# Kernel tuning notes

Hardware: AMD Instinct MI355X
Metric: run time of the kernel (lower is better)

## Reference

```python
"""One inference step of a hybrid decoder trunk (DEPTH layers), run for a prompt group and a sample group with the same weights.

Layer (pre-RMSNorm, plain residual adds):
  h = x + 1/2 * SwiGLU_1(rms(x))                              # macaron half-step FFN before mixing
  u = rms(h); one combined projection u @ w_in -> columns partitioned into
      GLA {q,k,v,r, low-rank alpha}, retention {q,k,v,g}, branch gates {gate_gla, gate_ret}
  GLA branch: h_t = diag(alpha_t) h_{t-1} + k_t^T v_t, o_t = q_t h_t, alpha = sigmoid(.)^(1/16)
  retention branch: S_t = gamma_h S_{t-1} + k_t^T v_t, o_t = q_t S_t, rotary on q/k, gamma_h = 1 - 2^(-5-h)
  both: per-head RMS group norm, swish output gate, chunkwise-recurrent evaluation (exact per-token causality)
  merge: mix = sigmoid(gate_gla) * (o_gla @ w_out[:V_A]) + sigmoid(gate_ret) * (o_ret @ w_out[V_A:])
  h = h + mix; h = h + 1/2 * SwiGLU_2(rms(h))                  # macaron half-step FFN after mixing
  h = h + (p_i @ w_ple_proj) * sigmoid(rms(h) @ w_ple_gate)    # per-layer input embedding
final RMSNorm.

Inputs:  x_prompt (BATCH, SEQ, D_MODEL), x_sample (DEC_BATCH, DEC_SEQ, D_MODEL),
         state_gla (DEPTH, DEC_BATCH, N_HEADS_A, DK_A, DV_A), state_ret (DEPTH, DEC_BATCH, N_HEADS_R, DK_R, DV_R),
         p_prompt (DEPTH, BATCH, SEQ, D_PLE), p_sample (DEPTH, DEC_BATCH, DEC_SEQ, D_PLE), weights.
Outputs: (y_prompt (BATCH, SEQ, D_MODEL), y_sample (DEC_BATCH, DEC_SEQ, D_MODEL),
          new_state_gla_prompt (DEPTH, BATCH, N_HEADS_A, DK_A, DV_A), new_state_ret_prompt (DEPTH, BATCH, N_HEADS_R, DK_R, DV_R),
          new_state_gla_sample (DEPTH, DEC_BATCH, N_HEADS_A, DK_A, DV_A), new_state_ret_sample (DEPTH, DEC_BATCH, N_HEADS_R, DK_R, DV_R))
"""
import jax, jax.numpy as jnp
from jax import lax
import numpy as np

D_MODEL = 1024
BATCH = 8
SEQ = 2048
DEPTH = 1
DEC_BATCH = 128
DEC_SEQ = 4
PAST_LEN = 16384

N_HEADS_A = 4
DK_A = D_MODEL // 16
DV_A = D_MODEL // 8
LOW_RANK = 16
GATE_TAU = 16.0
N_HEADS_R = 4
DK_R = D_MODEL // 16
DV_R = D_MODEL // 8
ROPE_BASE = 10000.0
QK_A = N_HEADS_A * DK_A
V_A = N_HEADS_A * DV_A
QK_R = N_HEADS_R * DK_R
V_R = N_HEADS_R * DV_R
D_FF = ((8 * D_MODEL // 3) + 127) // 128 * 128
D_PLE = 256
CHUNK = 64
EPS = 1e-6
IN_SPLITS = (QK_A, QK_A, V_A, V_A, QK_R, QK_R, V_R, V_R, LOW_RANK, D_MODEL, D_MODEL)
IN_COLS = sum(IN_SPLITS)


def _split_points():
    return [int(c) for c in np.cumsum(IN_SPLITS)[:-1]]


def _ret_log_decay():
    h = jnp.arange(N_HEADS_R, dtype=jnp.float32)
    return jnp.log1p(-jnp.exp2(-5.0 - h))


def rmsnorm(x, w):
    xf = x.astype(jnp.float32)
    y = xf * lax.rsqrt(jnp.mean(xf * xf, axis=-1, keepdims=True) + EPS)
    return (y * w).astype(x.dtype)


def group_rmsnorm(o, w, dtype):
    B, T, H, dv = o.shape
    y = o * lax.rsqrt(jnp.mean(o * o, axis=-1, keepdims=True) + EPS)
    return (y * w.reshape(H, dv)).reshape(B, T, H * dv).astype(dtype)


def swiglu(x, w_in, w_out):
    a, b = jnp.split(x @ w_in, 2, axis=-1)
    return (jax.nn.silu(a) * b) @ w_out


def rotary(x, pos):
    d = x.shape[-1]
    half = d // 2
    freq = ROPE_BASE ** (-jnp.arange(half, dtype=jnp.float32) / half)
    ang = pos.astype(jnp.float32)[:, None] * freq[None, :]
    cos = jnp.cos(ang)[None, :, None, :]
    sin = jnp.sin(ang)[None, :, None, :]
    x1 = x[..., :half].astype(jnp.float32)
    x2 = x[..., half:].astype(jnp.float32)
    return jnp.concatenate([x1 * cos - x2 * sin, x1 * sin + x2 * cos], axis=-1).astype(x.dtype)


def gated_linear_scan(q, k, v, log_decay, s0, chunk):
    """Chunkwise evaluation of h_t = diag(exp(g_t)) h_{t-1} + k_t^T v_t, o_t = q_t h_t.
    q, k: (B, T, H, dk); v: (B, T, H, dv); log_decay: (B, T, H, dk) or (B, T, H, 1); s0: (B, H, dk, dv).
    Returns o (B, T, H, dv) float32 and final state (B, H, dk, dv) float32."""
    B, T, H, dk = q.shape
    dv = v.shape[-1]
    dg = log_decay.shape[-1]
    n = T // chunk

    def to_chunks(a):
        return a.astype(jnp.float32).reshape(B, n, chunk, H, a.shape[-1]).transpose(1, 0, 3, 2, 4)

    causal = jnp.tril(jnp.ones((chunk, chunk), dtype=bool))[:, :, None]

    def step(s, inp):
        qc, kc, vc, gc = inp
        b = jnp.cumsum(gc, axis=2)
        b_last = b[:, :, -1:, :]
        diff = b[:, :, :, None, :] - b[:, :, None, :, :]
        decay = jnp.exp(jnp.where(causal, diff, -jnp.inf))
        if dg == 1:
            scores = jnp.einsum('bhid,bhjd->bhij', qc, kc) * decay[..., 0]
        else:
            scores = jnp.einsum('bhid,bhjd,bhijd->bhij', qc, kc, decay)
        o = jnp.einsum('bhij,bhjv->bhiv', scores, vc) + jnp.einsum('bhid,bhdv->bhiv', qc * jnp.exp(b), s)
        s_new = jnp.exp(b_last)[:, :, 0, :, None] * s + jnp.einsum('bhjd,bhjv->bhdv', kc * jnp.exp(b_last - b), vc)
        return s_new, o

    s_final, o = lax.scan(step, s0.astype(jnp.float32),
                          (to_chunks(q), to_chunks(k), to_chunks(v), to_chunks(log_decay)))
    o = o.transpose(1, 0, 3, 2, 4).reshape(B, T, H, dv)
    return o, s_final


def trunk_layer(x, p, s_gla0, s_ret0, pos,
                norm_ffn1, w_ffn1_in, w_ffn1_out, norm_mix, w_in, w_alpha_up, b_alpha,
                gn_gla, gn_ret, w_out, norm_ffn2, w_ffn2_in, w_ffn2_out,
                norm_ple, w_ple_gate, w_ple_proj):
    B, T, _ = x.shape
    chunk = CHUNK if T % CHUNK == 0 else T
    h = x + 0.5 * swiglu(rmsnorm(x, norm_ffn1), w_ffn1_in, w_ffn1_out)
    u = rmsnorm(h, norm_mix)
    qa, ka, va, ra, qr, kr, vr, gr, a_low, gate_a, gate_r = jnp.split(u @ w_in, _split_points(), axis=-1)
    qa = qa.reshape(B, T, N_HEADS_A, DK_A) * (DK_A ** -0.5)
    ka = ka.reshape(B, T, N_HEADS_A, DK_A)
    va = va.reshape(B, T, N_HEADS_A, DV_A)
    log_alpha = jax.nn.log_sigmoid((a_low @ w_alpha_up + b_alpha).astype(jnp.float32)) / GATE_TAU
    log_alpha = log_alpha.reshape(B, T, N_HEADS_A, DK_A)
    oa, s_gla = gated_linear_scan(qa, ka, va, log_alpha, s_gla0, chunk)
    oa = group_rmsnorm(oa, gn_gla, x.dtype) * jax.nn.silu(ra)
    qr = rotary(qr.reshape(B, T, N_HEADS_R, DK_R), pos)
    kr = rotary(kr.reshape(B, T, N_HEADS_R, DK_R), pos) * (DK_R ** -0.5)
    vr = vr.reshape(B, T, N_HEADS_R, DV_R)
    log_gamma = jnp.broadcast_to(_ret_log_decay()[None, None, :, None], (B, T, N_HEADS_R, 1))
    orr, s_ret = gated_linear_scan(qr, kr, vr, log_gamma, s_ret0, chunk)
    orr = group_rmsnorm(orr, gn_ret, x.dtype) * jax.nn.silu(gr)
    mix = jax.nn.sigmoid(gate_a) * (oa @ w_out[:V_A]) + jax.nn.sigmoid(gate_r) * (orr @ w_out[V_A:])
    h = h + mix
    h = h + 0.5 * swiglu(rmsnorm(h, norm_ffn2), w_ffn2_in, w_ffn2_out)
    h = h + (p @ w_ple_proj) * jax.nn.sigmoid(rmsnorm(h, norm_ple) @ w_ple_gate)
    return h, s_gla, s_ret


def setup_inputs(seed: int = 0) -> dict:
    key = jax.random.key(seed)
    ks = jax.random.split(key, 24)
    f32 = jnp.float32
    nrm = lambda k, shape, s: jax.random.normal(k, shape, f32) * s
    gain = lambda k, n: 1.0 + 0.02 * jax.random.normal(k, (DEPTH, n), f32)
    return {
        "x_prompt": nrm(ks[0], (BATCH, SEQ, D_MODEL), 1.0),
        "x_sample": nrm(ks[1], (DEC_BATCH, DEC_SEQ, D_MODEL), 1.0),
        "state_gla": nrm(ks[2], (DEPTH, DEC_BATCH, N_HEADS_A, DK_A, DV_A), 0.5),
        "state_ret": nrm(ks[3], (DEPTH, DEC_BATCH, N_HEADS_R, DK_R, DV_R), 0.5),
        "p_prompt": nrm(ks[4], (DEPTH, BATCH, SEQ, D_PLE), 1.0),
        "p_sample": nrm(ks[5], (DEPTH, DEC_BATCH, DEC_SEQ, D_PLE), 1.0),
        "norm_ffn1": gain(ks[6], D_MODEL),
        "w_ffn1_in": nrm(ks[7], (DEPTH, D_MODEL, 2 * D_FF), D_MODEL ** -0.5),
        "w_ffn1_out": nrm(ks[8], (DEPTH, D_FF, D_MODEL), D_FF ** -0.5),
        "norm_mix": gain(ks[9], D_MODEL),
        "w_in": nrm(ks[10], (DEPTH, D_MODEL, IN_COLS), D_MODEL ** -0.5),
        "w_alpha_up": nrm(ks[11], (DEPTH, LOW_RANK, QK_A), LOW_RANK ** -0.5),
        "b_alpha": nrm(ks[12], (DEPTH, QK_A), 0.01),
        "gn_gla": gain(ks[13], V_A),
        "gn_ret": gain(ks[14], V_R),
        "w_out": nrm(ks[15], (DEPTH, V_A + V_R, D_MODEL), (V_A + V_R) ** -0.5),
        "norm_ffn2": gain(ks[16], D_MODEL),
        "w_ffn2_in": nrm(ks[17], (DEPTH, D_MODEL, 2 * D_FF), D_MODEL ** -0.5),
        "w_ffn2_out": nrm(ks[18], (DEPTH, D_FF, D_MODEL), D_FF ** -0.5),
        "norm_ple": gain(ks[19], D_MODEL),
        "w_ple_gate": nrm(ks[20], (DEPTH, D_MODEL, D_MODEL), D_MODEL ** -0.5),
        "w_ple_proj": nrm(ks[21], (DEPTH, D_PLE, D_MODEL), D_PLE ** -0.5),
        "norm_final": 1.0 + 0.02 * jax.random.normal(ks[22], (D_MODEL,), f32),
    }


def reference(x_prompt, x_sample, state_gla, state_ret, p_prompt, p_sample,
              norm_ffn1, w_ffn1_in, w_ffn1_out, norm_mix, w_in, w_alpha_up, b_alpha,
              gn_gla, gn_ret, w_out, norm_ffn2, w_ffn2_in, w_ffn2_out,
              norm_ple, w_ple_gate, w_ple_proj, norm_final):
    Bp, Tp, _ = x_prompt.shape
    Bs, Ts, _ = x_sample.shape
    pos_prompt = jnp.arange(Tp, dtype=jnp.int32)
    pos_sample = PAST_LEN + jnp.arange(Ts, dtype=jnp.int32)
    hp, hs = x_prompt, x_sample
    gla_p, ret_p, gla_s, ret_s = [], [], [], []
    for i in range(DEPTH):
        w = (norm_ffn1[i], w_ffn1_in[i], w_ffn1_out[i], norm_mix[i], w_in[i], w_alpha_up[i], b_alpha[i],
             gn_gla[i], gn_ret[i], w_out[i], norm_ffn2[i], w_ffn2_in[i], w_ffn2_out[i],
             norm_ple[i], w_ple_gate[i], w_ple_proj[i])
        zero_gla = jnp.zeros((Bp, N_HEADS_A, DK_A, DV_A), jnp.float32)
        zero_ret = jnp.zeros((Bp, N_HEADS_R, DK_R, DV_R), jnp.float32)
        hp, sa_p, sr_p = trunk_layer(hp, p_prompt[i], zero_gla, zero_ret, pos_prompt, *w)
        hs, sa_s, sr_s = trunk_layer(hs, p_sample[i], state_gla[i], state_ret[i], pos_sample, *w)
        gla_p.append(sa_p.astype(state_gla.dtype))
        ret_p.append(sr_p.astype(state_ret.dtype))
        gla_s.append(sa_s.astype(state_gla.dtype))
        ret_s.append(sr_s.astype(state_ret.dtype))
    y_prompt = rmsnorm(hp, norm_final)
    y_sample = rmsnorm(hs, norm_final)
    return (y_prompt, y_sample, jnp.stack(gla_p), jnp.stack(ret_p), jnp.stack(gla_s), jnp.stack(ret_s))
```

## Files before the change

### kernel.hip

```cpp
#include <hip/hip_runtime.h>
#include <hip/hip_cooperative_groups.h>
#include <cstdio>
#include <cstdint>
namespace cg = cooperative_groups;
#ifndef MK_SINGLE
#define MK_SINGLE 1
#endif
constexpr int MP = 16384, MS = 512, MT = MP + MS, DM = 1024, FF = 2816, NQKV = 3328, DPLE = 256, WIN_N = 5136;
namespace pg8 {
#define PG8_LAS __attribute__((address_space(3)))
typedef unsigned short bf16_t;
typedef short bf16x8 __attribute__((ext_vector_type(8)));
typedef float f32x4 __attribute__((ext_vector_type(4)));
typedef unsigned u32x4 __attribute__((ext_vector_type(4)));
constexpr int BM = 256, BK = 64, HALF = 128, HTB = HALF * BK * 2  , STAGE_BYTES = 8 * HTB, NXCD = 8, WGM = 8;

__host__ __device__ __forceinline__ int lds_byte(int r, int c) { const int st = (r >> 4) * 2 + (c >> 5), rr = r & 15, cc = c & 31, ob = rr * 64 + cc * 2; return st * 1024 + (ob ^ (((ob >> 9) & 1) << 5)); }
__host__ __device__ __forceinline__ void stage_rc(int b, int& R, int& C) { const int st = b / 1024, sb = b % 1024, swz = sb ^ (((sb >> 9) & 1) << 5); R = (st >> 1) * 16 + swz / 64; C = (st & 1) * 32 + (swz % 64) / 2; }
__host__ __device__ __forceinline__ int perm32(int rho) { const int n = rho >> 4, i = rho & 15; return 8 * (i >> 2) + 4 * n + (i & 3); }

struct Unit { int pm, pn; };
struct Gemm { const bf16_t* A; const bf16_t* Bt; int M, N, K, lda, ldb; };

struct StaticOrder {
    int nM, nN, nwg, G, c;
    __host__ __device__ void init(int M, int N, int G_, int c_) { nM = M / BM; nN = N / BM; nwg = nM * nN; G = G_; c = c_; }
    __host__ __device__ bool next(int i, Unit& u) const {
        const long L = (long)i * G + c; if (L >= nwg) return false;
        int wgid = (int)L; { const int q = nwg / NXCD, r = nwg % NXCD, xcd = wgid % NXCD, off = wgid / NXCD; wgid = (xcd < r ? xcd * (q + 1) : r * (q + 1) + (xcd - r) * q) + off; }
        const int nig = WGM * nN, gid = wgid / nig, fm = gid * WGM, gsz = (nM - fm) < WGM ? (nM - fm) : WGM;
        u.pm = fm + ((wgid % nig) % gsz); u.pn = (wgid % nig) / gsz; return true;
    }
    __device__ __forceinline__ void a_ready(const Unit&) const {}
    __device__ __forceinline__ void done(const Unit&) const {}
};


__device__ __forceinline__ unsigned cvt_pk_bf16(float lo, float hi) { unsigned r; asm volatile("v_cvt_pk_bf16_f32 %0, %1, %2" : "=v"(r) : "v"(lo), "v"(hi)); return r; }
__device__ __forceinline__ u32x4 pack8(const f32x4 a, const f32x4 b) { u32x4 w; w.x = cvt_pk_bf16(a[0], a[1]); w.y = cvt_pk_bf16(a[2], a[3]); w.z = cvt_pk_bf16(b[0], b[1]); w.w = cvt_pk_bf16(b[2], b[3]); return w; }
__device__ __forceinline__ void unpack8(const u32x4 w, f32x4& a, f32x4& b) {
    a[0] = __uint_as_float(w.x << 16); a[1] = __uint_as_float(w.x & 0xffff0000u); a[2] = __uint_as_float(w.y << 16); a[3] = __uint_as_float(w.y & 0xffff0000u);
    b[0] = __uint_as_float(w.z << 16); b[1] = __uint_as_float(w.z & 0xffff0000u); b[2] = __uint_as_float(w.w << 16); b[3] = __uint_as_float(w.w & 0xffff0000u); }
__device__ __forceinline__ float sigm(float x) { return __builtin_amdgcn_rcpf(1.0f + __builtin_amdgcn_exp2f(-1.4426950408889634f * x)); }
__device__ __forceinline__ f32x4 sigm4(const f32x4 x) { f32x4 r; r[0] = sigm(x[0]); r[1] = sigm(x[1]); r[2] = sigm(x[2]); r[3] = sigm(x[3]); return r; }
__device__ __forceinline__ f32x4 silu4(const f32x4 x) { return x * sigm4(x); }
__device__ __forceinline__ float dot4(const f32x4 a) { return (a[0] * a[0] + a[1] * a[1]) + (a[2] * a[2] + a[3] * a[3]); }
__device__ __forceinline__ float row_rs(const float* rp, int row) {
    const f32x4 a = *(const f32x4*)(rp + ((size_t)0 * 16896 + row) * 4), b = *(const f32x4*)(rp + ((size_t)1 * 16896 + row) * 4), c = *(const f32x4*)(rp + ((size_t)2 * 16896 + row) * 4), d = *(const f32x4*)(rp + ((size_t)3 * 16896 + row) * 4);
    const float s = (((a[0] + a[1]) + (a[2] + a[3])) + ((b[0] + b[1]) + (b[2] + b[3]))) + (((c[0] + c[1]) + (c[2] + c[3])) + ((d[0] + d[1]) + (d[2] + d[3])));
    return rsqrtf(s * (1.0f / 1024.0f) + 1e-6f);
}

struct EpiSwiGLU {
    static constexpr bool PERM = true, AFTER_DRAIN = false;
    bf16_t* G; const float* rp;
    __device__ __forceinline__ void operator()(const f32x4 (&acc)[2][2][4][2], const Unit& u, int wr, int wc, int fr, int fq) const {
        const int row0 = u.pm * BM + wr * 64 + fr, col0 = u.pn * 128 + wc * 32 + 8 * fq;
#pragma unroll
        for (int ai = 0; ai < 2; ++ai)
#pragma unroll
            for (int m = 0; m < 4; ++m) { const int row = row0 + ai * HALF + m * 16; const float r = rp ? row_rs(rp, row) : 1.0f;
                const f32x4 g0 = silu4(acc[ai][0][m][0] * r) * (acc[ai][1][m][0] * r), g1 = silu4(acc[ai][0][m][1] * r) * (acc[ai][1][m][1] * r);
                *(u32x4*)(G + (size_t)row * 2816 + col0) = pack8(g0, g1); }
    }
};
struct EpiResid {
    static constexpr bool PERM = true, AFTER_DRAIN = false;
    const float* baseP; const float* baseS; float* H; bf16_t* XO; float* rp;
    __device__ __forceinline__ void operator()(const f32x4 (&acc)[2][2][4][2], const Unit& u, int wr, int wc, int fr, int fq) const {
        const int row0 = u.pm * BM + wr * 64 + fr, col0 = u.pn * BM + wc * 32 + 8 * fq;
#pragma unroll
        for (int ai = 0; ai < 2; ++ai)
#pragma unroll
            for (int m = 0; m < 4; ++m) { const int row = row0 + ai * HALF + m * 16;
                const float* bp = (row < 16384 ? baseP + (size_t)row * 1024 : baseS + (size_t)(row - 16384) * 1024) + col0; float ss = 0.f;
#pragma unroll
                for (int bj = 0; bj < 2; ++bj) { const f32x4 x0 = *(const f32x4*)(bp + bj * HALF), x1 = *(const f32x4*)(bp + bj * HALF + 4);
                    const f32x4 h0 = x0 + acc[ai][bj][m][0] * 0.5f, h1 = x1 + acc[ai][bj][m][1] * 0.5f; const size_t o = (size_t)row * 1024 + col0 + bj * HALF;
                    *(f32x4*)(H + o) = h0; *(f32x4*)(H + o + 4) = h1; *(u32x4*)(XO + o) = pack8(h0, h1); ss += dot4(h0) + dot4(h1); }
                ss += __shfl_xor(ss, 16); ss += __shfl_xor(ss, 32);
                if (fq == 0) rp[((size_t)u.pn * 16896 + row) * 4 + wc] = ss; }
    }
};
struct EpiQKV {
    static constexpr bool PERM = true, AFTER_DRAIN = false;
    bf16_t *QK, *V, *RG; float* AL; const float* rp; const float* b_alpha; const float* cosT; const float* sinT;
    __device__ __forceinline__ void operator()(const f32x4 (&acc)[2][2][4][2], const Unit& u, int wr, int wc, int fr, int fq) const {
        const int pn = u.pn; int mode = 0, cb = 0; bf16_t* dst = QK; float sc = 1.0f;
        if (pn == 0) { sc = 0.125f; } else if (pn == 1) { cb = 256; } else if (pn <= 3) { dst = V; cb = (pn - 2) * 256; } else if (pn <= 5) { mode = 1; dst = RG; cb = (pn - 4) * 256; }
        else if (pn == 6) { mode = 2; cb = 512; } else if (pn == 7) { mode = 2; cb = 768; sc = 0.125f; } else if (pn <= 9) { dst = V; cb = 512 + (pn - 8) * 256; }
        else if (pn <= 11) { mode = 1; dst = RG; cb = 512 + (pn - 10) * 256; } else { mode = 3; }
        const int row0 = u.pm * BM + wr * 64 + fr;
#pragma unroll
        for (int ai = 0; ai < 2; ++ai)
#pragma unroll
            for (int m = 0; m < 4; ++m) { const int row = row0 + ai * HALF + m * 16; const float r = row_rs(rp, row) * sc;
                if (mode <= 1) {
#pragma unroll
                    for (int bj = 0; bj < 2; ++bj) { f32x4 v0 = acc[ai][bj][m][0] * r, v1 = acc[ai][bj][m][1] * r; if (mode == 1) { v0 = silu4(v0); v1 = silu4(v1); }
                        *(u32x4*)(dst + (size_t)row * 1024 + cb + bj * HALF + wc * 32 + 8 * fq) = pack8(v0, v1); }
                } else if (mode == 2) {
                    const int pidx = row < 16384 ? (row & 2047) : 2048 + (row & 3);
                    const f32x4 c0 = *(const f32x4*)(cosT + pidx * 32 + 8 * fq), c1 = *(const f32x4*)(cosT + pidx * 32 + 8 * fq + 4), s0 = *(const f32x4*)(sinT + pidx * 32 + 8 * fq), s1 = *(const f32x4*)(sinT + pidx * 32 + 8 * fq + 4);
                    const f32x4 x10 = acc[ai][0][m][0] * r, x11 = acc[ai][0][m][1] * r, x20 = acc[ai][1][m][0] * r, x21 = acc[ai][1][m][1] * r;
                    bf16_t* o = dst + (size_t)row * 1024 + cb + wc * 64 + 8 * fq;
                    *(u32x4*)(o) = pack8(x10 * c0 - x20 * s0, x11 * c1 - x21 * s1); *(u32x4*)(o + 32) = pack8(x10 * s0 + x20 * c0, x11 * s1 + x21 * c1);
                } else {
#pragma unroll
                    for (int bj = 0; bj < 2; ++bj) { const int col = bj * HALF + wc * 32 + 8 * fq;
#pragma unroll
                        for (int n = 0; n < 2; ++n) { const f32x4 x = acc[ai][bj][m][n] * r + *(const f32x4*)(b_alpha + col + 4 * n); f32x4 y;
#pragma unroll
                            for (int e = 0; e < 4; ++e) y[e] = (fminf(x[e], 0.f) - __logf(1.0f + __expf(-fabsf(x[e])))) * 0.0625f;
                            *(f32x4*)(AL + (size_t)row * 256 + col + 4 * n) = y; } }
                }
            }
    }
};
struct EpiSig {
    static constexpr bool PERM = true, AFTER_DRAIN = false;
    bf16_t* S; const float* rp;
    __device__ __forceinline__ void operator()(const f32x4 (&acc)[2][2][4][2], const Unit& u, int wr, int wc, int fr, int fq) const {
        const int row0 = u.pm * BM + wr * 64 + fr, col0 = u.pn * BM + wc * 32 + 8 * fq;
#pragma unroll
        for (int ai = 0; ai < 2; ++ai)
#pragma unroll
            for (int m = 0; m < 4; ++m) { const int row = row0 + ai * HALF + m * 16; const float r = row_rs(rp, row);
#pragma unroll
                for (int bj = 0; bj < 2; ++bj) *(u32x4*)(S + (size_t)row * 1024 + col0 + bj * HALF) = pack8(sigm4(acc[ai][bj][m][0] * r), sigm4(acc[ai][bj][m][1] * r)); }
    }
};
struct EpiGateAcc {
    static constexpr bool PERM = true, AFTER_DRAIN = false;
    const bf16_t* S; float* H; bf16_t* XO; float* rp;
    __device__ __forceinline__ void operator()(const f32x4 (&acc)[2][2][4][2], const Unit& u, int wr, int wc, int fr, int fq) const {
        const int row0 = u.pm * BM + wr * 64 + fr, col0 = u.pn * BM + wc * 32 + 8 * fq;
#pragma unroll
        for (int ai = 0; ai < 2; ++ai)
#pragma unroll
            for (int m = 0; m < 4; ++m) { const int row = row0 + ai * HALF + m * 16; float ss = 0.f;
#pragma unroll
                for (int bj = 0; bj < 2; ++bj) { const size_t o = (size_t)row * 1024 + col0 + bj * HALF; f32x4 s0, s1; unpack8(*(const u32x4*)(S + o), s0, s1);
                    const f32x4 h0 = *(const f32x4*)(H + o) + s0 * acc[ai][bj][m][0], h1 = *(const f32x4*)(H + o + 4) + s1 * acc[ai][bj][m][1];
                    *(f32x4*)(H + o) = h0; *(f32x4*)(H + o + 4) = h1; if (XO) *(u32x4*)(XO + o) = pack8(h0, h1); ss += dot4(h0) + dot4(h1); }
                if (rp) { ss += __shfl_xor(ss, 16); ss += __shfl_xor(ss, 32); if (fq == 0) rp[((size_t)u.pn * 16896 + row) * 4 + wc] = ss; } }
    }
};

template <class Epi, class Sched, bool ALIGN_EPI = false, bool SP2 = false>
__device__ __forceinline__ void gemm_phase(PG8_LAS unsigned char* lds, const Gemm g, const Sched& S, const Epi& E) {
    const int tid = threadIdx.x, wid = __builtin_amdgcn_readfirstlane(tid >> 6), lane = tid & 63, wr = wid >> 2, wc = wid & 3, fr = lane & 15, fq = lane >> 4;
    const int K = g.K, nt = K / BK;
    unsigned voffA[2], voffB[2];
#pragma unroll
    for (int i = 0; i < 2; ++i) { int R, C; stage_rc(tid * 16 + i * 8192, R, C); const int Rb = Epi::PERM ? ((R & ~31) + perm32(R & 31)) : R;
        voffA[i] = (unsigned)(R * g.lda + C) * 2u; voffB[i] = (unsigned)(Rb * g.ldb + C) * 2u; }
    const size_t kstep = (size_t)(BK * 2);
    const size_t hstepA = (size_t)HALF * g.lda * 2, hstepB = (size_t)HALF * g.ldb * 2;
    const size_t tstepA = 2 * hstepA, tstepB = 2 * hstepB;
    const unsigned ldsw = (unsigned)wid * 1024u;
    const int aoff = lds_byte(wr * 64 + fr, fq * 8), boff = lds_byte(wc * 32 + fr, fq * 8);
#define PG8_SA(b, h) (((b) * 2 + (h)) * HTB)
#define PG8_SB(b, h) ((4 + (b) * 2 + (h)) * HTB)
#define PG8_STAGE(bufoff, gbase, voff) do { _Pragma("unroll") for (int _i = 0; _i < 2; ++_i) \
        __builtin_amdgcn_global_load_lds((const unsigned*)((const char*)(gbase) + (voff)[_i]), (PG8_LAS unsigned*)(lds + (bufoff) + ldsw + _i * 8192), 16, 0, 0); } while (0)
#define PG8_LDA(dst, b, h) do { _Pragma("unroll") for (int m = 0; m < 4; ++m) _Pragma("unroll") for (int k = 0; k < 2; ++k) dst[m][k] = *(const PG8_LAS bf16x8*)(lds + PG8_SA(b, h) + aoff + m * 2048 + k * 1024); } while (0)
#define PG8_LDB(dst, b, h) do { _Pragma("unroll") for (int n = 0; n < 2; ++n) _Pragma("unroll") for (int k = 0; k < 2; ++k) dst[n][k] = *(const PG8_LAS bf16x8*)(lds + PG8_SB(b, h) + boff + n * 2048 + k * 1024); } while (0)
#define PG8_MMA(ai, bj, At, Bt) do { __builtin_amdgcn_s_setprio(1); _Pragma("unroll") for (int m = 0; m < 4; ++m) _Pragma("unroll") for (int n = 0; n < 2; ++n) _Pragma("unroll") for (int k = 0; k < 2; ++k) \
        acc[ai][bj][m][n] = __builtin_amdgcn_mfma_f32_16x16x32_bf16(Bt[n][k], At[m][k], acc[ai][bj][m][n], 0, 0, 0); __builtin_amdgcn_s_setprio(0); } while (0)
#define PG8_WAIT_V(n) asm volatile("s_waitcnt vmcnt(" #n ")" ::: "memory")
#define PG8_WAIT_L(n) asm volatile("s_waitcnt lgkmcnt(" #n ")" ::: "memory")
#define PG8_BAR __builtin_amdgcn_s_barrier()
#define PG8_SCHED __builtin_amdgcn_sched_barrier(0)
    Unit cur, nxt; int ui = 0;
    if (!S.next(0, cur)) return;
    f32x4 acc[2][2][4][2];
#pragma unroll
    for (int a = 0; a < 2; ++a)
#pragma unroll
        for (int b = 0; b < 2; ++b)
#pragma unroll
            for (int m = 0; m < 4; ++m)
#pragma unroll
                for (int n = 0; n < 2; ++n) acc[a][b][m][n] = (f32x4){0.f, 0.f, 0.f, 0.f};
    bf16x8 At[4][2], B0[2][2], B1[2][2];
    const char* cA = (const char*)g.A + (size_t)cur.pm * tstepA; const char* cB = (const char*)g.Bt + (size_t)cur.pn * tstepB;
    S.a_ready(cur);
    if constexpr (SP2) {
        PG8_STAGE(PG8_SB(0, 0), cB, voffB); PG8_STAGE(PG8_SB(0, 1), cB + hstepB, voffB); PG8_STAGE(PG8_SA(0, 0), cA, voffA); PG8_STAGE(PG8_SA(0, 1), cA + hstepA, voffA);
        if (wr == 1) PG8_BAR;
        PG8_WAIT_V(2); PG8_BAR;
        PG8_STAGE(PG8_SB(1, 0), cB + kstep, voffB); PG8_STAGE(PG8_SA(1, 0), cA + kstep, voffA); PG8_STAGE(PG8_SB(1, 1), cB + hstepB + kstep, voffB);
        PG8_WAIT_V(6); PG8_BAR;
    } else {
        PG8_STAGE(PG8_SB(0, 0), cB, voffB); PG8_STAGE(PG8_SA(0, 0), cA, voffA); PG8_STAGE(PG8_SB(0, 1), cB + hstepB, voffB); PG8_STAGE(PG8_SA(0, 1), cA + hstepA, voffA);
        if (wr == 1) PG8_BAR;
        PG8_WAIT_V(4); PG8_BAR;
        PG8_STAGE(PG8_SB(1, 0), cB + kstep, voffB); PG8_STAGE(PG8_SA(1, 0), cA + kstep, voffA); PG8_STAGE(PG8_SB(1, 1), cB + hstepB + kstep, voffB);
        PG8_WAIT_V(6); PG8_BAR;
    }
    for (;;) {
        const bool has_next = S.next(ui + 1, nxt);
        const char* nA = has_next ? (const char*)g.A + (size_t)nxt.pm * tstepA : cA; const char* nB = has_next ? (const char*)g.Bt + (size_t)nxt.pn * tstepB : cB;
        for (int t = 0; t < nt; t += 2) {
            const bool last = (t == nt - 2);
            const char* a1 = cA + (size_t)(t + 1) * kstep;
            const char* a2 = last ? nA : cA + (size_t)(t + 2) * kstep; const char* b2 = last ? nB : cB + (size_t)(t + 2) * kstep;
            const char* a3 = a2 + kstep; const char* b3 = b2 + kstep;
            if (last && has_next) S.a_ready(nxt);
            if constexpr (SP2) {
            PG8_LDB(B0, 0, 0); PG8_LDB(B1, 0, 1); PG8_SCHED; PG8_LDA(At, 0, 0); PG8_STAGE(PG8_SA(1, 1), a1 + hstepA, voffA);
            PG8_WAIT_V(8); PG8_WAIT_L(0); PG8_BAR; PG8_MMA(0, 0, At, B0); PG8_MMA(0, 1, At, B1); PG8_BAR; PG8_SCHED;
            PG8_LDA(At, 0, 1); PG8_STAGE(PG8_SB(0, 0), b2, voffB); PG8_STAGE(PG8_SB(0, 1), b2 + hstepB, voffB); PG8_STAGE(PG8_SA(0, 0), a2, voffA);
            PG8_WAIT_V(8); PG8_WAIT_L(0); PG8_BAR; PG8_MMA(1, 0, At, B0); PG8_MMA(1, 1, At, B1); PG8_BAR; PG8_SCHED;
            PG8_LDB(B0, 1, 0); PG8_LDB(B1, 1, 1); PG8_SCHED; PG8_LDA(At, 1, 0); PG8_STAGE(PG8_SA(0, 1), a2 + hstepA, voffA);
            PG8_WAIT_V(8); PG8_WAIT_L(0); PG8_BAR; PG8_MMA(0, 0, At, B0); PG8_MMA(0, 1, At, B1); PG8_BAR; PG8_SCHED;
            PG8_LDA(At, 1, 1); PG8_STAGE(PG8_SB(1, 0), b3, voffB); PG8_STAGE(PG8_SB(1, 1), b3 + hstepB, voffB); PG8_STAGE(PG8_SA(1, 0), a3, voffA);
            PG8_WAIT_V(8); PG8_WAIT_L(0); PG8_BAR; PG8_MMA(1, 0, At, B0); PG8_MMA(1, 1, At, B1); PG8_BAR; PG8_SCHED;
            } else {
            PG8_LDB(B0, 0, 0); PG8_SCHED; PG8_LDA(At, 0, 0); PG8_STAGE(PG8_SA(1, 1), a1 + hstepA, voffA);
            PG8_WAIT_L(8); PG8_BAR; PG8_WAIT_L(0); PG8_MMA(0, 0, At, B0); PG8_BAR; PG8_SCHED;
            PG8_LDB(B1, 0, 1); PG8_STAGE(PG8_SB(0, 0), b2, voffB);
            PG8_BAR; PG8_WAIT_L(0); PG8_MMA(0, 1, At, B1); PG8_BAR;
            PG8_LDA(At, 0, 1); PG8_STAGE(PG8_SA(0, 0), a2, voffA);
            PG8_BAR; PG8_WAIT_L(0); PG8_MMA(1, 0, At, B0); PG8_BAR; PG8_SCHED;
            PG8_STAGE(PG8_SB(0, 1), b2 + hstepB, voffB);
            PG8_WAIT_V(6); PG8_BAR; PG8_MMA(1, 1, At, B1); PG8_BAR;
            PG8_LDB(B0, 1, 0); PG8_SCHED; PG8_LDA(At, 1, 0); PG8_STAGE(PG8_SA(0, 1), a2 + hstepA, voffA);
            PG8_WAIT_L(8); PG8_BAR; PG8_WAIT_L(0); PG8_MMA(0, 0, At, B0); PG8_BAR; PG8_SCHED;
            PG8_LDB(B1, 1, 1); PG8_STAGE(PG8_SB(1, 0), b3, voffB);
            PG8_BAR; PG8_WAIT_L(0); PG8_MMA(0, 1, At, B1); PG8_BAR;
            PG8_LDA(At, 1, 1); PG8_STAGE(PG8_SA(1, 0), a3, voffA);
            PG8_BAR; PG8_WAIT_L(0); PG8_MMA(1, 0, At, B0); PG8_BAR; PG8_SCHED;
            PG8_STAGE(PG8_SB(1, 1), b3 + hstepB, voffB);
            PG8_WAIT_V(6); PG8_BAR; PG8_MMA(1, 1, At, B1); PG8_BAR;
            }
        }
        if constexpr (ALIGN_EPI) { if (wr == 0) PG8_BAR; }
        if constexpr (!Epi::AFTER_DRAIN) { E(acc, cur, wr, wc, fr, fq); S.done(cur); }
        if (!has_next) break;
#pragma unroll
        for (int a = 0; a < 2; ++a)
#pragma unroll
            for (int b = 0; b < 2; ++b)
#pragma unroll
                for (int m = 0; m < 4; ++m)
#pragma unroll
                    for (int n = 0; n < 2; ++n) acc[a][b][m][n] = (f32x4){0.f, 0.f, 0.f, 0.f};
        cur = nxt; cA = nA; cB = nB; ++ui;
        if constexpr (ALIGN_EPI) { if (wr == 1) PG8_BAR; }
    }
    PG8_WAIT_V(0);
    if constexpr (!ALIGN_EPI) { if (wr == 0) PG8_BAR; }
    PG8_BAR;
    if constexpr (Epi::AFTER_DRAIN) { E.fused(acc, cur, wr, wc, fr, fq, lds, wid, lane); S.done(cur); }
#undef PG8_SA
#undef PG8_SB
#undef PG8_STAGE
#undef PG8_LDA
#undef PG8_LDB
#undef PG8_MMA
#undef PG8_WAIT_V
#undef PG8_WAIT_L
#undef PG8_BAR
#undef PG8_SCHED
}
}

constexpr int NWAVES = 8;
constexpr size_t MiB = 1u << 20, HMiB = 1u << 19;
constexpr size_t WS_W1T = 1 * MiB, WS_W1OT = 12 * MiB, WS_WQKVT = 17 * MiB + HMiB, WS_WGAT = 24 * MiB, WS_WGRT = 26 * MiB, WS_WOT = 28 * MiB, WS_W2T = 30 * MiB, WS_W2OT = 41 * MiB,
                 WS_WPGT = 46 * MiB + HMiB, WS_WPPT = 48 * MiB + HMiB;
constexpr size_t WS_XN = 49 * MiB, WS_XN2 = 82 * MiB, WS_QK = 115 * MiB, WS_V = 148 * MiB, WS_RG = 181 * MiB, WS_AL = 214 * MiB, WS_G = 115 * MiB;
constexpr size_t WS_RP1 = 230 * MiB + HMiB, WS_RP2 = WS_RP1 + MiB + MiB / 4, WS_RP3 = WS_RP2 + MiB + MiB / 4, WS_COS = WS_RP3 + MiB + MiB / 4, WS_SIN = WS_COS + HMiB, WS_PBF = WS_SIN + HMiB, WS_END = WS_PBF + 9 * MiB;
static_assert(WS_END <= 256 * MiB, "d_ws map");
static_assert(WS_G + (size_t)MT * FF * 2 <= WS_AL, "G overlays QK|V|RG only");
constexpr size_t OUT_YS = (size_t)MP * DM, OUT_GP = OUT_YS + (size_t)MS * DM, OUT_RP = OUT_GP + 262144, OUT_GS = OUT_RP + 262144, OUT_RS = OUT_GS + 4194304;
constexpr int LDS_BYTES = 147456, RING_BYTES = 131072;

#define LAS __attribute__((address_space(3)))
typedef unsigned short bf16;
typedef unsigned v4u __attribute__((ext_vector_type(4)));
typedef float f32x4 __attribute__((ext_vector_type(4)));
typedef short bf16x8 __attribute__((ext_vector_type(8)));
#define LDS_WAIT() asm volatile("s_waitcnt lgkmcnt(0)" ::: "memory")
__device__ __forceinline__ unsigned f2bf(float f) { unsigned u = __builtin_bit_cast(unsigned, f); return (u + 0x7fffu + ((u >> 16) & 1u)) >> 16; }
__device__ __forceinline__ unsigned pk2(float lo, float hi) { return f2bf(lo) | (f2bf(hi) << 16); }
__device__ __forceinline__ float bf2f(unsigned short v) { return __uint_as_float((unsigned)v << 16); }
__device__ __forceinline__ float wave_sum(float v) {
#pragma unroll
    for (int o = 1; o < 64; o <<= 1) v += __shfl_xor(v, o);
    return v;
}
static __device__ const float ROPE_FREQ[32] = {1.000000000e+00f, 7.498942614e-01f, 5.623413324e-01f, 4.216965139e-01f, 3.162277639e-01f, 2.371373773e-01f, 1.778279394e-01f, 1.333521307e-01f, 1.000000015e-01f, 7.498941571e-02f, 5.623413250e-02f, 4.216965288e-02f, 3.162277490e-02f, 2.371373773e-02f, 1.778279431e-02f, 1.333521493e-02f, 9.999999776e-03f, 7.498941850e-03f, 5.623413250e-03f, 4.216964822e-03f, 3.162277630e-03f, 2.371373586e-03f, 1.778279431e-03f, 1.333521446e-03f, 1.000000047e-03f, 7.498942432e-04f, 5.623413017e-04f, 4.216965172e-04f, 3.162277571e-04f, 2.371373703e-04f, 1.778279402e-04f, 1.333521504e-04f};
__device__ __forceinline__ float ret_lg(int h) { return h == 0 ? -0.0317486983145803f : h == 1 ? -0.015748356968139168f : h == 2 ? -0.007843177461025893f : -0.003913899321136329f; }

struct Args { const float* in[23]; float* out; unsigned char* ws; int ph_lo, ph_hi; };

__device__ __forceinline__ void p0_item(const float* W, int N, int k0, int n0, bf16* WT, int K, int drow0, const float* sc, LAS float* scr, int lane) {
#pragma unroll 8
    for (int i = 0; i < 32; ++i) { const int kk = 2 * i + (lane >> 5); float v = W[(size_t)(k0 + kk) * N + n0 + (lane & 31)]; if (sc) v *= sc[k0 + kk]; scr[kk * 33 + (lane & 31)] = v; }
    LDS_WAIT(); asm volatile("" ::: "memory");
    const int c = lane & 7;
#pragma unroll
    for (int j = 0; j < 4; ++j) { const int n = (lane >> 3) + 8 * j; const LAS float* s = scr + (8 * c) * 33 + n;
        v4u o; o.x = pk2(s[0 * 33], s[1 * 33]); o.y = pk2(s[2 * 33], s[3 * 33]); o.z = pk2(s[4 * 33], s[5 * 33]); o.w = pk2(s[6 * 33], s[7 * 33]);
        *(v4u*)(WT + (size_t)(drow0 + n) * K + k0 + 8 * c) = o; }
    LDS_WAIT(); asm volatile("" ::: "memory");
}
__device__ __forceinline__ void p0_ffn_in(const float* W, bf16* WT, const float* sc, int r, LAS float* scr, int lane) {
    const int kb = r / 176, nb = r % 176, n0 = nb * 32, which = n0 / 2816, hid = n0 % 2816;
    p0_item(W, 5632, kb * 64, n0, WT, 1024, (hid / 128) * 256 + which * 128 + (hid % 128), sc, scr, lane);
}
__device__ __forceinline__ void p0_plain(const float* W, int K, int N, bf16* WT, const float* sc, int r, LAS float* scr, int lane) {
    const int nblk = N / 32, kb = r / nblk, nb = r % nblk;
    p0_item(W, N, kb * 64, nb * 32, WT, K, nb * 32, sc, scr, lane);
}
__device__ __forceinline__ void prologue(const Args& a, LAS unsigned char* lds, int vcu, int G, int tid) {
    const int lane = tid & 63, wave = __builtin_amdgcn_readfirstlane(tid >> 6);
    unsigned char* ws = a.ws;
    LAS float* scr = (LAS float*)(lds + wave * 16384);
    const int gw = vcu * NWAVES + wave, NGW = G * NWAVES;
    const float* w_in = a.in[10];
    constexpr int I_A = 2816, I_B = 1408, I_C = 1536, I_D = 512, I_F = 512, I_J = 128;
    constexpr int NITEMS = 2 * I_A + 2 * I_B + I_C + 2 * I_D + 2 * I_F + I_J;
    for (int it = gw; it < NITEMS; it += NGW) {
        int r = it;
        if (r < I_A) { p0_ffn_in(a.in[7], (bf16*)(ws + WS_W1T), nullptr, r, scr, lane); continue; } r -= I_A;
        if (r < I_A) { p0_ffn_in(a.in[17], (bf16*)(ws + WS_W2T), a.in[16], r, scr, lane); continue; } r -= I_A;
        if (r < I_B) { p0_plain(a.in[8], 2816, 1024, (bf16*)(ws + WS_W1OT), nullptr, r, scr, lane); continue; } r -= I_B;
        if (r < I_B) { p0_plain(a.in[18], 2816, 1024, (bf16*)(ws + WS_W2OT), nullptr, r, scr, lane); continue; } r -= I_B;
        if (r < I_C) { const int kb = r / 96, nb = r % 96, n0 = nb * 32; int d0 = n0;
            if (n0 >= 1536 && n0 < 2048) { const int base = n0 < 1792 ? 1536 : 1792, loc = n0 - base; d0 = base + ((loc & 63) >> 5) * 128 + (loc >> 6) * 32; }
            p0_item(w_in, WIN_N, kb * 64, n0, (bf16*)(ws + WS_WQKVT), 1024, d0, a.in[9], scr, lane); continue; } r -= I_C;
        if (r < I_D) { const int kb = r / 32, nb = r % 32; p0_item(w_in, WIN_N, kb * 64, 3088 + nb * 32, (bf16*)(ws + WS_WGAT), 1024, nb * 32, a.in[9], scr, lane); continue; } r -= I_D;
        if (r < I_D) { const int kb = r / 32, nb = r % 32; p0_item(w_in, WIN_N, kb * 64, 4112 + nb * 32, (bf16*)(ws + WS_WGRT), 1024, nb * 32, a.in[9], scr, lane); continue; } r -= I_D;
        if (r < I_F) { p0_plain(a.in[15], 1024, 1024, (bf16*)(ws + WS_WOT), nullptr, r, scr, lane); continue; } r -= I_F;
        if (r < I_F) { p0_plain(a.in[20], 1024, 1024, (bf16*)(ws + WS_WPGT), a.in[19], r, scr, lane); continue; } r -= I_F;
        p0_plain(a.in[21], 256, 1024, (bf16*)(ws + WS_WPPT), nullptr, r, scr, lane);
    }
    const int gt = vcu * (NWAVES * 64) + tid, NGT = G * NWAVES * 64;
    { const float* wau = a.in[11]; const float* nm = a.in[9]; bf16* WT = (bf16*)(ws + WS_WQKVT);
      for (int task = gt; task < 256 * 128; task += NGT) { const int j = task >> 7, k8 = (task & 127) * 8; float wj[16];
#pragma unroll
          for (int r = 0; r < 16; ++r) wj[r] = wau[r * 256 + j];
          float o[8];
#pragma unroll
          for (int kk = 0; kk < 8; ++kk) { const f32x4* p = (const f32x4*)(w_in + (size_t)(k8 + kk) * WIN_N + 3072); float s = 0.f;
#pragma unroll
              for (int q = 0; q < 4; ++q) { const f32x4 x = p[q]; s += x[0] * wj[4 * q] + x[1] * wj[4 * q + 1] + x[2] * wj[4 * q + 2] + x[3] * wj[4 * q + 3]; }
              o[kk] = s * nm[k8 + kk]; }
          v4u w; w.x = pk2(o[0], o[1]); w.y = pk2(o[2], o[3]); w.z = pk2(o[4], o[5]); w.w = pk2(o[6], o[7]);
          *(v4u*)(WT + (size_t)(3072 + j) * 1024 + k8) = w; } }
    { const f32x4* nw = (const f32x4*)a.in[6] + lane; bf16* XN = (bf16*)(ws + WS_XN);
      for (int m = gw; m < MT; m += NGW) { const float* xrow = m < MP ? a.in[0] + (size_t)m * DM : a.in[1] + (size_t)(m - MP) * DM;
          const f32x4* xr = (const f32x4*)xrow + lane; f32x4 v[4]; float s = 0.f;
#pragma unroll
          for (int j = 0; j < 4; ++j) { v[j] = xr[64 * j]; s += pg8::dot4(v[j]); }
          const float rs = rsqrtf(wave_sum(s) * (1.f / DM) + 1e-6f);
          unsigned long long* o8 = (unsigned long long*)(XN + (size_t)m * DM) + lane;
#pragma unroll
          for (int j = 0; j < 4; ++j) { const f32x4 g = nw[64 * j]; o8[64 * j] = (unsigned long long)pk2(v[j][0] * rs * g[0], v[j][1] * rs * g[1]) | ((unsigned long long)pk2(v[j][2] * rs * g[2], v[j][3] * rs * g[3]) << 32); } } }
    { bf16* PB = (bf16*)(ws + WS_PBF);
      for (int task = gt; task < MT * DPLE / 8; task += NGT) { const size_t e = (size_t)task * 8; const float* src = e < (size_t)MP * DPLE ? a.in[4] + e : a.in[5] + (e - (size_t)MP * DPLE);
          const f32x4 x0 = *(const f32x4*)src, x1 = *(const f32x4*)(src + 4); v4u w; w.x = pk2(x0[0], x0[1]); w.y = pk2(x0[2], x0[3]); w.z = pk2(x1[0], x1[1]); w.w = pk2(x1[2], x1[3]);
          *(v4u*)(PB + e) = w; } }
    { float* cT = (float*)(ws + WS_COS); float* sT = (float*)(ws + WS_SIN);
      for (int task = gt; task < 2052 * 32; task += NGT) { const int pi = task >> 5, d = task & 31, pos = pi < 2048 ? pi : 16384 + (pi - 2048);
          const float ang = (float)pos * ROPE_FREQ[d]; double t = (double)ang * 0.15915494309189535; t -= __builtin_rint(t); const float tf = (float)t;
          cT[task] = __builtin_amdgcn_cosf(tf); sT[task] = __builtin_amdgcn_sinf(tf); } }
}

constexpr int LQ = 72, LO = 136;
constexpr int S_Q = 0, S_K = 9216, S_KT = 18432, S_VT = 27648, S_P = 46080, S_ST = 55296, S_O = 73728, S_TOT = 91136, S_LAM = 93184, S_PART = 93440;
#define MFMA16(a, b, c) __builtin_amdgcn_mfma_f32_16x16x32_bf16(a, b, c, 0, 0, 0)
__device__ __forceinline__ void scan_prompt(LAS unsigned char* lds, int item, const Args& a, int tid) {
    const int b = item >> 3, hb = item & 7, br = hb >> 2, h = hb & 3;
    const int lane = tid & 63, w = __builtin_amdgcn_readfirstlane(tid >> 6), fr = lane & 15, fq = lane >> 4;
    unsigned char* ws = a.ws;
    const bf16* QK = (const bf16*)(ws + WS_QK); const bf16* V = (const bf16*)(ws + WS_V); bf16* RG = (bf16*)(ws + WS_RG); const float* AL = (const float*)(ws + WS_AL);
    LAS bf16* sQ = (LAS bf16*)(lds + S_Q); LAS bf16* sK = (LAS bf16*)(lds + S_K); LAS bf16* sKT = (LAS bf16*)(lds + S_KT); LAS bf16* sVT = (LAS bf16*)(lds + S_VT);
    LAS bf16* sP = (LAS bf16*)(lds + S_P); LAS bf16* sST = (LAS bf16*)(lds + S_ST); LAS bf16* sO = (LAS bf16*)(lds + S_O);
    LAS float* sTOT = (LAS float*)(lds + S_TOT); LAS float* sLAM = (LAS float*)(lds + S_LAM); LAS float* sPART = (LAS float*)(lds + S_PART);
    const float lg = ret_lg(h);
    const int qoff = br * 512 + h * 64, koff = qoff + 256, voff = br * 512 + h * 128;
    const float gnw = (br ? a.in[14] : a.in[13])[h * 128 + w * 16 + fr];
    f32x4 accS[4];
#pragma unroll
    for (int i = 0; i < 4; ++i) accS[i] = (f32x4){0.f, 0.f, 0.f, 0.f};
    for (int i = tid; i < 128 * LQ / 2; i += 512) ((LAS unsigned*)(lds + S_ST))[i] = 0u;
    unsigned short pq[8], pk[8]; float pg[8]; v4u pv[2], pr[2];
#define SCAN_PREFETCH(ch) do { const size_t row0_ = (size_t)b * 2048 + (size_t)(ch) * 64; \
        _Pragma("unroll") for (int i = 0; i < 8; ++i) { const size_t row = row0_ + w * 8 + i; pq[i] = QK[row * 1024 + qoff + lane]; pk[i] = QK[row * 1024 + koff + lane]; pg[i] = br ? lg : AL[row * 256 + h * 64 + lane]; } \
        _Pragma("unroll") for (int j = 0; j < 2; ++j) { const int p = tid + j * 512, t = p >> 4, c8 = (p & 15) * 8; pv[j] = *(const v4u*)(V + (row0_ + t) * 1024 + voff + c8); pr[j] = *(const v4u*)(RG + (row0_ + t) * 1024 + voff + c8); } } while (0)
    SCAN_PREFETCH(0);
    for (int ch = 0; ch < 32; ++ch) {
        const size_t row0 = (size_t)b * 2048 + (size_t)ch * 64;
        float bl[8], qf[8], kf[8]; float run = 0.f;
#pragma unroll
        for (int i = 0; i < 8; ++i) { run += pg[i]; bl[i] = run; qf[i] = bf2f(pq[i]); kf[i] = bf2f(pk[i]); }
        sTOT[w * 64 + lane] = run;
        __syncthreads();
        float off = 0.f, tot = 0.f;
#pragma unroll
        for (int s = 0; s < 8; ++s) { const float x = sTOT[s * 64 + lane]; tot += x; if (s < w) off += x; }
#pragma unroll
        for (int i = 0; i < 8; ++i) { const int t = w * 8 + i; const float bb = off + bl[i];
            sQ[t * LQ + lane] = (bf16)f2bf(qf[i] * __expf(bb)); sK[t * LQ + lane] = (bf16)f2bf(kf[i] * __expf(-bb)); sKT[lane * LQ + t] = (bf16)f2bf(kf[i] * __expf(tot - bb)); }
        if (w == 0) sLAM[lane] = __expf(tot);
#pragma unroll
        for (int j = 0; j < 2; ++j) { const int p = tid + j * 512, t = p >> 4, c8 = (p & 15) * 8; const v4u x = pv[j];
            sVT[(c8 + 0) * LQ + t] = (bf16)(x.x & 0xffffu); sVT[(c8 + 1) * LQ + t] = (bf16)(x.x >> 16); sVT[(c8 + 2) * LQ + t] = (bf16)(x.y & 0xffffu); sVT[(c8 + 3) * LQ + t] = (bf16)(x.y >> 16);
            sVT[(c8 + 4) * LQ + t] = (bf16)(x.z & 0xffffu); sVT[(c8 + 5) * LQ + t] = (bf16)(x.z >> 16); sVT[(c8 + 6) * LQ + t] = (bf16)(x.w & 0xffffu); sVT[(c8 + 7) * LQ + t] = (bf16)(x.w >> 16); }
        v4u rr[2]; rr[0] = pr[0]; rr[1] = pr[1];
        if (ch + 1 < 32) SCAN_PREFETCH(ch + 1);
        __syncthreads();
        { const int it = w >> 1;
#pragma unroll
          for (int jj = 0; jj < 2; ++jj) { const int jt = (w & 1) * 2 + jj; f32x4 p = (f32x4){0.f, 0.f, 0.f, 0.f};
              if (jt <= it) {
#pragma unroll
                  for (int ks = 0; ks < 2; ++ks) { const bf16x8 x = *(const LAS bf16x8*)(sQ + (it * 16 + fr) * LQ + ks * 32 + fq * 8), y = *(const LAS bf16x8*)(sK + (jt * 16 + fr) * LQ + ks * 32 + fq * 8); p = MFMA16(x, y, p); } }
#pragma unroll
              for (int r = 0; r < 4; ++r) { const int gi = it * 16 + 4 * fq + r, gj = jt * 16 + fr; sP[gi * LQ + gj] = (bf16)f2bf(gj <= gi ? p[r] : 0.f); } } }
#pragma unroll
        for (int dt = 0; dt < 4; ++dt) { const float lam = sLAM[dt * 16 + fr]; accS[dt] = accS[dt] * lam;
#pragma unroll
            for (int ks = 0; ks < 2; ++ks) { const bf16x8 x = *(const LAS bf16x8*)(sVT + (w * 16 + fr) * LQ + ks * 32 + fq * 8), y = *(const LAS bf16x8*)(sKT + (dt * 16 + fr) * LQ + ks * 32 + fq * 8); accS[dt] = MFMA16(x, y, accS[dt]); } }
        __syncthreads();
        f32x4 accO[4];
        { bf16x8 bv[2], bs[2];
#pragma unroll
          for (int ks = 0; ks < 2; ++ks) { bv[ks] = *(const LAS bf16x8*)(sVT + (w * 16 + fr) * LQ + ks * 32 + fq * 8); bs[ks] = *(const LAS bf16x8*)(sST + (w * 16 + fr) * LQ + ks * 32 + fq * 8); }
#pragma unroll
          for (int it = 0; it < 4; ++it) { f32x4 o = (f32x4){0.f, 0.f, 0.f, 0.f};
#pragma unroll
              for (int ks = 0; ks < 2; ++ks) { const bf16x8 x = *(const LAS bf16x8*)(sP + (it * 16 + fr) * LQ + ks * 32 + fq * 8); o = MFMA16(x, bv[ks], o); }
#pragma unroll
              for (int ks = 0; ks < 2; ++ks) { const bf16x8 x = *(const LAS bf16x8*)(sQ + (it * 16 + fr) * LQ + ks * 32 + fq * 8); o = MFMA16(x, bs[ks], o); }
              accO[it] = o;
#pragma unroll
              for (int r = 0; r < 4; ++r) { float s = o[r] * o[r]; s += __shfl_xor(s, 1); s += __shfl_xor(s, 2); s += __shfl_xor(s, 4); s += __shfl_xor(s, 8); if (fr == 0) sPART[(it * 16 + 4 * fq + r) * 8 + w] = s; } } }
        __syncthreads();
#pragma unroll
        for (int it = 0; it < 4; ++it)
#pragma unroll
            for (int r = 0; r < 4; ++r) { const int i = it * 16 + 4 * fq + r; const f32x4 p0 = *(const LAS f32x4*)(sPART + i * 8), p1 = *(const LAS f32x4*)(sPART + i * 8 + 4);
                const float ss = ((p0[0] + p0[1]) + (p0[2] + p0[3])) + ((p1[0] + p1[1]) + (p1[2] + p1[3])); const float rs = rsqrtf(ss * (1.0f / 128.0f) + 1e-6f);
                sO[i * LO + w * 16 + fr] = (bf16)f2bf(accO[it][r] * rs * gnw); }
#pragma unroll
        for (int dt = 0; dt < 4; ++dt)
#pragma unroll
            for (int r = 0; r < 4; ++r) sST[(w * 16 + 4 * fq + r) * LQ + dt * 16 + fr] = (bf16)f2bf(accS[dt][r]);
        __syncthreads();
#pragma unroll
        for (int j = 0; j < 2; ++j) { const int p = tid + j * 512, i = p >> 4, c8 = (p & 15) * 8; const v4u o8 = *(const LAS v4u*)(sO + i * LO + c8); const v4u g8 = rr[j]; v4u w8;
            w8.x = pk2(__uint_as_float(o8.x << 16) * __uint_as_float(g8.x << 16), __uint_as_float(o8.x & 0xffff0000u) * __uint_as_float(g8.x & 0xffff0000u));
            w8.y = pk2(__uint_as_float(o8.y << 16) * __uint_as_float(g8.y << 16), __uint_as_float(o8.y & 0xffff0000u) * __uint_as_float(g8.y & 0xffff0000u));
            w8.z = pk2(__uint_as_float(o8.z << 16) * __uint_as_float(g8.z << 16), __uint_as_float(o8.z & 0xffff0000u) * __uint_as_float(g8.z & 0xffff0000u));
            w8.w = pk2(__uint_as_float(o8.w << 16) * __uint_as_float(g8.w << 16), __uint_as_float(o8.w & 0xffff0000u) * __uint_as_float(g8.w & 0xffff0000u));
            *(v4u*)(RG + (row0 + i) * 1024 + voff + c8) = w8; }
    }
#undef SCAN_PREFETCH
    float* so = a.out + (br ? OUT_RP : OUT_GP) + (size_t)(b * 4 + h) * 8192;
#pragma unroll
    for (int dt = 0; dt < 4; ++dt)
#pragma unroll
        for (int r = 0; r < 4; ++r) so[(dt * 16 + fr) * 128 + w * 16 + 4 * fq + r] = accS[dt][r];
    __syncthreads();
}
__device__ __forceinline__ void scan_sample(LAS unsigned char* lds, int item, const Args& a, int tid) {
    const int bs = item >> 3, hb = item & 7, br = hb >> 2, h = hb & 3;
    const int lane = tid & 63, w = __builtin_amdgcn_readfirstlane(tid >> 6);
    unsigned char* ws = a.ws;
    const bf16* QK = (const bf16*)(ws + WS_QK); const bf16* Vb = (const bf16*)(ws + WS_V); bf16* RG = (bf16*)(ws + WS_RG); const float* AL = (const float*)(ws + WS_AL);
    LAS float* L = (LAS float*)lds;
    LAS float* sQ = L; LAS float* sK = L + 256; LAS float* sG = L + 512; LAS float* sV = L + 768; LAS float* sGT = L + 1280; LAS float* sQT = L + 1792; LAS float* sKH = L + 2048;
    LAS float* sLAM = L + 2304; LAS float* sPP = L + 2368; LAS float* sOP = L + 2384; LAS float* sSS = L + 4432;
    const size_t row0 = (size_t)MP + (size_t)bs * 4;
    const int qoff = br * 512 + h * 64, koff = qoff + 256, voff = br * 512 + h * 128;
    const float* S0 = (br ? a.in[3] : a.in[2]) + (size_t)(bs * 4 + h) * 8192;
    float* S1 = a.out + (br ? OUT_RS : OUT_GS) + (size_t)(bs * 4 + h) * 8192;
    const float* gn = (br ? a.in[14] : a.in[13]) + h * 128;
    const int c = tid & 127, dq = tid >> 7;
    float s0[16];
#pragma unroll
    for (int dd = 0; dd < 16; ++dd) s0[dd] = S0[(dq * 16 + dd) * 128 + c];
    if (tid < 256) { const int t = tid >> 6, d = tid & 63; const size_t row = row0 + t; sQ[t * 64 + d] = bf2f(QK[row * 1024 + qoff + d]); sK[t * 64 + d] = bf2f(QK[row * 1024 + koff + d]); sG[t * 64 + d] = br ? ret_lg(h) : AL[row * 256 + h * 64 + d]; }
    { const int t = tid >> 7; sV[t * 128 + c] = bf2f(Vb[(row0 + t) * 1024 + voff + c]); sGT[t * 128 + c] = bf2f(RG[(row0 + t) * 1024 + voff + c]); }
    const float gnc = gn[c];
    __syncthreads();
    if (tid < 64) { const int d = tid; float bc[4]; float run = 0.f;
#pragma unroll
        for (int t = 0; t < 4; ++t) { run += sG[t * 64 + d]; bc[t] = run; }
#pragma unroll
        for (int t = 0; t < 4; ++t) { sQT[t * 64 + d] = sQ[t * 64 + d] * __expf(bc[t]); sKH[t * 64 + d] = sK[t * 64 + d] * __expf(bc[3] - bc[t]); }
        sLAM[d] = __expf(bc[3]);
#pragma unroll
        for (int t = 0; t < 4; ++t)
#pragma unroll
            for (int j = 0; j < 4; ++j) if (j <= t) { float p = sQ[t * 64 + d] * sK[j * 64 + d] * __expf(bc[t] - bc[j]); p = wave_sum(p); if (d == 0) sPP[t * 4 + j] = p; } }
    __syncthreads();
    { float po[4] = {0.f, 0.f, 0.f, 0.f}; float vj[4];
#pragma unroll
      for (int j = 0; j < 4; ++j) vj[j] = sV[j * 128 + c];
#pragma unroll
      for (int dd = 0; dd < 16; ++dd) { const int d = dq * 16 + dd; const float s = s0[dd];
#pragma unroll
          for (int t = 0; t < 4; ++t) po[t] += sQT[t * 64 + d] * s;
          float sn = sLAM[d] * s;
#pragma unroll
          for (int j = 0; j < 4; ++j) sn += sKH[j * 64 + d] * vj[j];
          S1[d * 128 + c] = sn; }
#pragma unroll
      for (int t = 0; t < 4; ++t) sOP[(dq * 4 + t) * 128 + c] = po[t]; }
    __syncthreads();
    { const int t = tid >> 7; float o = (sOP[(0 * 4 + t) * 128 + c] + sOP[(1 * 4 + t) * 128 + c]) + (sOP[(2 * 4 + t) * 128 + c] + sOP[(3 * 4 + t) * 128 + c]);
#pragma unroll
      for (int j = 0; j < 4; ++j) if (j <= t) o += sPP[t * 4 + j] * sV[j * 128 + c];
      const float ss = wave_sum(o * o); if (lane == 0) sSS[w] = ss;
      __syncthreads();
      const float rs = rsqrtf((sSS[2 * t] + sSS[2 * t + 1]) * (1.0f / 128.0f) + 1e-6f);
      RG[(row0 + t) * 1024 + voff + c] = (bf16)f2bf(o * rs * gnc * sGT[t * 128 + c]); }
    __syncthreads();
}

#define XB_TMO      128
#define XB_XCNT(j)  (256  + 64 * (j))
#define XB_XSUB(j)  (1280 + 64 * (j))
#define XB_XGEN(j)  (2304 + 64 * (j))
#define XB_TOP      3328
#define XB_TOPGEN   3392
#define XCD_BAR_WORDS 3456
#define XB_SPIN_CAP (1u << 18)

__device__ __forceinline__ unsigned xb_ld(unsigned* p)              { return __hip_atomic_load(p, __ATOMIC_RELAXED, __HIP_MEMORY_SCOPE_AGENT); }
__device__ __forceinline__ unsigned xb_add(unsigned* p, unsigned v) { return __hip_atomic_fetch_add(p, v, __ATOMIC_RELAXED, __HIP_MEMORY_SCOPE_AGENT); }
__device__ __forceinline__ unsigned xb_xcc_id() { return (unsigned)__builtin_amdgcn_s_getreg((3 << 11) | 20) & 0xFu; }
#define XB_SPIN(cond, bar) do { unsigned _sp = 0; while (cond) { __builtin_amdgcn_s_sleep(1); \
    if ((++_sp & 255u) == 0u) { if (xb_ld(&(bar)[XB_TMO])) break; if (_sp > XB_SPIN_CAP) { atomicAdd(&(bar)[XB_TMO], 1u); break; } } } } while (0)

struct XcdBarrier {
    unsigned* bar; unsigned x;
    volatile LAS unsigned* st;
};

__device__ __forceinline__ XcdBarrier xcd_barrier_post(unsigned* bar, volatile LAS unsigned* st) {
    XcdBarrier b; b.bar = bar; b.x = xb_xcc_id(); b.st = st;
    if (threadIdx.x == 0) (void)xb_add(&bar[XB_XCNT(b.x)], 1u);
    return b;
}
__device__ __forceinline__ void xcd_barrier_complete(unsigned* bar, unsigned x, unsigned& nloc, unsigned& nx) {
    const unsigned G = gridDim.x * gridDim.y * gridDim.z;
    unsigned sum, cnt, mine, sp = 0u;
    for (;;) {
        sum = 0u; cnt = 0u; mine = 0u;
#pragma unroll
        for (unsigned j = 0; j < 16; ++j) { const unsigned c = xb_ld(&bar[XB_XCNT(j)]); sum += c; cnt += (c > 0u) ? 1u : 0u; mine = (j == x) ? c : mine; }
        if (sum == G) break;
        __builtin_amdgcn_s_sleep(1);
        if ((++sp & 255u) == 0u) { if (xb_ld(&bar[XB_TMO])) break; if (sp > XB_SPIN_CAP) { atomicAdd(&bar[XB_TMO], 1u); break; } }
    }
    nloc = mine > 0u ? mine : 1u; nx = cnt > 0u ? cnt : 1u;
}

__device__ __forceinline__ void xcd_barrier(const XcdBarrier& b) {
    asm volatile("s_waitcnt vmcnt(0)" ::: "memory");
    __syncthreads();
    if (threadIdx.x == 0) {
        unsigned* bar = b.bar;
        __builtin_amdgcn_s_waitcnt(0);
        unsigned nloc = b.st[0], nx = b.st[1];
        if (nloc == 0u) { xcd_barrier_complete(bar, b.x, nloc, nx); b.st[0] = nloc; b.st[1] = nx; }
        const unsigned old = xb_add(&bar[XB_XSUB(b.x)], 1u);
        const unsigned gen = old / nloc;
        if (old + 1u == (gen + 1u) * nloc) {
            __builtin_amdgcn_fence(__ATOMIC_RELEASE, "agent");
            asm volatile("s_waitcnt vmcnt(0)" ::: "memory");
            const unsigned og = xb_add(&bar[XB_TOP], 1u);
            const unsigned tg = og / nx;
            if (og + 1u == (tg + 1u) * nx) xb_add(&bar[XB_TOPGEN], 1u);
            else XB_SPIN(xb_ld(&bar[XB_TOPGEN]) == tg, bar);
            __builtin_amdgcn_fence(__ATOMIC_ACQUIRE, "agent");
            xb_add(&bar[XB_XGEN(b.x)], 1u);
            asm volatile("s_waitcnt vmcnt(0)" ::: "memory");
        } else {
            XB_SPIN(xb_ld(&bar[XB_XGEN(b.x)]) == gen, bar);
            __builtin_amdgcn_fence(__ATOMIC_ACQUIRE, "agent");
            asm volatile("s_waitcnt vmcnt(0)" ::: "memory");
        }
    }
    __syncthreads();
}

__global__ void __launch_bounds__(NWAVES * 64, 2) mk_fwd(Args args) {
    extern __shared__ __attribute__((aligned(16))) unsigned char lds_raw[];
    LAS unsigned char* lds = (LAS unsigned char*)lds_raw;
    const int tid = threadIdx.x, lane = tid & 63, wave = __builtin_amdgcn_readfirstlane(tid >> 6);
    const int G = gridDim.x, bx = blockIdx.x, vcu = (G % 8 == 0) ? (bx % 8) * (G / 8) + bx / 8 : bx;
    unsigned char* ws = args.ws;
    const int lo = args.ph_lo, hi = args.ph_hi;
#define IN(k) (lo <= (k) && (k) < hi)
#if MK_SINGLE
    volatile LAS unsigned* MISC = (volatile LAS unsigned*)(lds + RING_BYTES + 320);
    if (tid < 64) ((LAS unsigned*)(lds + RING_BYTES))[tid + 64] = 0u;
    __syncthreads();
    XcdBarrier bar = xcd_barrier_post((unsigned*)ws + 4096, MISC + 8);
    if (hi > 1000) cg::this_grid().sync();
#define SEAM(k) do { if (IN(k) && IN((k) + 1)) xcd_barrier(bar); } while (0)
#else
#define SEAM(k) do { } while (0)
#endif
    bf16* XN = (bf16*)(ws + WS_XN); bf16* XN2 = (bf16*)(ws + WS_XN2); bf16* GB = (bf16*)(ws + WS_G);
    bf16* QK = (bf16*)(ws + WS_QK); bf16* VB = (bf16*)(ws + WS_V); bf16* RG = (bf16*)(ws + WS_RG); float* AL = (float*)(ws + WS_AL);
    float* RP1 = (float*)(ws + WS_RP1); float* RP2 = (float*)(ws + WS_RP2); float* RP3 = (float*)(ws + WS_RP3);
    float* H = args.out;

    if (IN(0)) { prologue(args, lds, vcu, G, tid); } SEAM(0);
    if (IN(1)) {
        pg8::Gemm g{XN, (const bf16*)(ws + WS_W1T), MT, 2 * FF, DM, DM, DM}; pg8::StaticOrder S; S.init(MT, 2 * FF, G, bx);
        pg8::EpiSwiGLU E{GB, nullptr};
        pg8::gemm_phase<pg8::EpiSwiGLU, pg8::StaticOrder, true, true>(lds, g, S, E);
    } SEAM(1);
    if (IN(2)) {
        pg8::Gemm g{GB, (const bf16*)(ws + WS_W1OT), MT, DM, FF, FF, FF}; pg8::StaticOrder S; S.init(MT, DM, G, bx);
        pg8::EpiResid E{args.in[0], args.in[1], H, XN, RP1};
        pg8::gemm_phase<pg8::EpiResid, pg8::StaticOrder, true, true>(lds, g, S, E);
    } SEAM(2);
    if (IN(3)) {
        pg8::Gemm g{XN, (const bf16*)(ws + WS_WQKVT), MT, NQKV, DM, DM, DM}; pg8::StaticOrder S; S.init(MT, NQKV, G, bx);
        pg8::EpiQKV E{QK, VB, RG, AL, RP1, args.in[12], (const float*)(ws + WS_COS), (const float*)(ws + WS_SIN)};
        pg8::gemm_phase<pg8::EpiQKV, pg8::StaticOrder, true, true>(lds, g, S, E);
    } SEAM(3);
    if (IN(4)) {
        if (G >= 128) { if (bx < 64) scan_prompt(lds, bx, args, tid); else for (int it = bx - 64; it < 1024; it += G - 64) scan_sample(lds, it, args, tid); }
        else { for (int it = bx; it < 64; it += G) scan_prompt(lds, it, args, tid); for (int it = bx; it < 1024; it += G) scan_sample(lds, it, args, tid); }
    } SEAM(4);
    if (IN(5)) {
        pg8::StaticOrder S; S.init(MT, DM, G, bx);
        { pg8::Gemm g{XN, (const bf16*)(ws + WS_WGAT), MT, DM, DM, DM, DM}; pg8::EpiSig E{QK, RP1}; pg8::gemm_phase<pg8::EpiSig, pg8::StaticOrder, true, true>(lds, g, S, E); }
        { pg8::Gemm g{XN, (const bf16*)(ws + WS_WGRT), MT, DM, DM, DM, DM}; pg8::EpiSig E{VB, RP1}; pg8::gemm_phase<pg8::EpiSig, pg8::StaticOrder, true, true>(lds, g, S, E); }
        { pg8::Gemm g{RG, (const bf16*)(ws + WS_WOT), MT, DM, 512, DM, DM}; pg8::EpiGateAcc E{QK, H, nullptr, nullptr}; pg8::gemm_phase<pg8::EpiGateAcc, pg8::StaticOrder, true, true>(lds, g, S, E); }
        { pg8::Gemm g{RG + 512, (const bf16*)(ws + WS_WOT) + 512, MT, DM, 512, DM, DM}; pg8::EpiGateAcc E{VB, H, XN2, RP2}; pg8::gemm_phase<pg8::EpiGateAcc, pg8::StaticOrder, true, true>(lds, g, S, E); }
    } SEAM(5);
    if (IN(6)) {
        pg8::Gemm g{XN2, (const bf16*)(ws + WS_W2T), MT, 2 * FF, DM, DM, DM}; pg8::StaticOrder S; S.init(MT, 2 * FF, G, bx);
        pg8::EpiSwiGLU E{GB, RP2};
        pg8::gemm_phase<pg8::EpiSwiGLU, pg8::StaticOrder, true, true>(lds, g, S, E);
    } SEAM(6);
    if (IN(7)) {
        pg8::Gemm g{GB, (const bf16*)(ws + WS_W2OT), MT, DM, FF, FF, FF}; pg8::StaticOrder S; S.init(MT, DM, G, bx);
        pg8::EpiResid E{H, H + (size_t)MP * DM, H, XN, RP3};
        pg8::gemm_phase<pg8::EpiResid, pg8::StaticOrder, true, true>(lds, g, S, E);
    } SEAM(7);
    if (IN(8)) {
        pg8::StaticOrder S; S.init(MT, DM, G, bx);
        { pg8::Gemm g{XN, (const bf16*)(ws + WS_WPGT), MT, DM, DM, DM, DM}; pg8::EpiSig E{QK, RP3}; pg8::gemm_phase<pg8::EpiSig, pg8::StaticOrder, true, true>(lds, g, S, E); }
        { pg8::Gemm g{(const bf16*)(ws + WS_PBF), (const bf16*)(ws + WS_WPPT), MT, DM, DPLE, DPLE, DPLE}; pg8::EpiGateAcc E{QK, H, nullptr, nullptr}; pg8::gemm_phase<pg8::EpiGateAcc, pg8::StaticOrder, true, true>(lds, g, S, E); }
    } SEAM(8);
    if (IN(9)) {
        const f32x4* nw = (const f32x4*)args.in[22] + lane; const int gw = vcu * NWAVES + wave, NGW = G * NWAVES;
        for (int m = gw; m < MT; m += NGW) { f32x4* xr = (f32x4*)(H + (size_t)m * DM) + lane; f32x4 v[4]; float s = 0.f;
#pragma unroll
            for (int j = 0; j < 4; ++j) { v[j] = xr[64 * j]; s += pg8::dot4(v[j]); }
            const float rs = rsqrtf(wave_sum(s) * (1.f / DM) + 1e-6f);
#pragma unroll
            for (int j = 0; j < 4; ++j) xr[64 * j] = v[j] * rs * nw[64 * j]; }
    }
#undef IN
#undef SEAM
}

extern "C" void kernel_launch(void* const* d_in, const int* in_sizes, int n_in, void* d_out, int out_size, void* d_ws, size_t ws_size, hipStream_t stream) {
    static int grid = 0;
    if (grid == 0) {
        if (n_in != 23 || ws_size < WS_END) { fprintf(stderr, "kernel_launch: unexpected inputs (n_in %d, ws %zu)\n", n_in, ws_size); grid = -1; return; }
        int dev = 0, cus = 0, per_cu = 0;
        if (hipGetDevice(&dev) != hipSuccess || hipDeviceGetAttribute(&cus, hipDeviceAttributeMultiprocessorCount, dev) != hipSuccess) { grid = -1; return; }
        if (hipFuncSetAttribute((const void*)mk_fwd, hipFuncAttributeMaxDynamicSharedMemorySize, LDS_BYTES) != hipSuccess) { fprintf(stderr, "kernel_launch: hipFuncSetAttribute failed\n"); grid = -1; return; }
        if (hipOccupancyMaxActiveBlocksPerMultiprocessor(&per_cu, (const void*)mk_fwd, NWAVES * 64, LDS_BYTES) != hipSuccess || per_cu < 1) { per_cu = 1; (void)hipGetLastError(); }
        grid = cus * 1;
    }
    if (grid < 0) return;
    Args a{};
    for (int i = 0; i < 23; ++i) a.in[i] = (const float*)d_in[i];
    a.out = (float*)d_out; a.ws = (unsigned char*)d_ws;
#if MK_SINGLE
    if (hipMemsetAsync(d_ws, 0, 65536, stream) != hipSuccess) { fprintf(stderr, "kernel_launch: hipMemsetAsync failed\n"); return; }
    a.ph_lo = 0; a.ph_hi = 10;
    void* kargs[] = {&a};
    hipError_t e = hipLaunchCooperativeKernel((const void*)mk_fwd, dim3(grid), dim3(NWAVES * 64), kargs, LDS_BYTES, stream);
    if (e != hipSuccess) fprintf(stderr, "kernel_launch: cooperative launch failed: %s (grid %d)\n", hipGetErrorString(e), grid);
#else
    for (int p = 0; p < 10; ++p) { a.ph_lo = p; a.ph_hi = p + 1; hipLaunchKernelGGL(mk_fwd, dim3(grid), dim3(NWAVES * 64), LDS_BYTES, stream, a); }
#endif
}
```

Measured before the change: 1.564 ms.

## Parallelize prompt chunkwise scan across chunks via three-pass state decomposition

Replaces the sequential per-chain prompt scan, where 64 blocks each walked 32 chunks in order, with three grid-wide passes. Pass one computes per-chunk local KV state contributions in parallel across all 2048 chunk units. Pass two runs a light prefix recurrence over chunk states per chain, interleaved with the sample scan. Pass three computes intra-chunk and inter-chunk outputs in parallel. The GLA cumulative log-decay prefix is folded into the QKV GEMM epilogue using DPP scans, and the retention cumulative decay becomes a precomputed table. The aim is to remove the serial latency and low occupancy of the old scan, at the cost of two extra grid barriers and workspace traffic for the chunk states.

```diff
diff --git a/kernel.hip b/kernel.hip
--- a/kernel.hip
+++ b/kernel.hip
@@ -105,16 +105,35 @@
                     const f32x4 x10 = acc[ai][0][m][0] * r, x11 = acc[ai][0][m][1] * r, x20 = acc[ai][1][m][0] * r, x21 = acc[ai][1][m][1] * r;
                     bf16_t* o = dst + (size_t)row * 1024 + cb + wc * 64 + 8 * fq;
                     *(u32x4*)(o) = pack8(x10 * c0 - x20 * s0, x11 * c1 - x21 * s1); *(u32x4*)(o + 32) = pack8(x10 * s0 + x20 * c0, x11 * s1 + x21 * c1);
-                } else {
-#pragma unroll
-                    for (int bj = 0; bj < 2; ++bj) { const int col = bj * HALF + wc * 32 + 8 * fq;
-#pragma unroll
-                        for (int n = 0; n < 2; ++n) { const f32x4 x = acc[ai][bj][m][n] * r + *(const f32x4*)(b_alpha + col + 4 * n); f32x4 y;
-#pragma unroll
-                            for (int e = 0; e < 4; ++e) y[e] = (fminf(x[e], 0.f) - __logf(1.0f + __expf(-fabsf(x[e])))) * 0.0625f;
-                            *(f32x4*)(AL + (size_t)row * 256 + col + 4 * n) = y; } }
                 }
             }
+        if (mode == 3) {
+            const bool prompt = u.pm < 64;
+#pragma unroll
+            for (int ai = 0; ai < 2; ++ai) { float rr[4];
+#pragma unroll
+                for (int m = 0; m < 4; ++m) rr[m] = row_rs(rp, row0 + ai * HALF + m * 16);
+#pragma unroll
+                for (int bj = 0; bj < 2; ++bj)
+#pragma unroll
+                    for (int n = 0; n < 2; ++n) { const int col = bj * HALF + wc * 32 + 8 * fq + 4 * n; const f32x4 bb = *(const f32x4*)(b_alpha + col); f32x4 y[4];
+#pragma unroll
+                        for (int m = 0; m < 4; ++m) { const f32x4 x = acc[ai][bj][m][n] * rr[m] + bb;
+#pragma unroll
+                            for (int e = 0; e < 4; ++e) y[m][e] = (fminf(x[e], 0.f) - __logf(1.0f + __expf(-fabsf(x[e])))) * 0.0625f; }
+                        if (prompt) { f32x4 run = (f32x4){0.f, 0.f, 0.f, 0.f};
+#pragma unroll
+                            for (int m = 0; m < 4; ++m) {
+#pragma unroll
+                                for (int e = 0; e < 4; ++e) { float v = y[m][e];
+                                    v += __int_as_float(__builtin_amdgcn_update_dpp(0, __float_as_int(v), 0x111, 0xF, 0xF, true));
+                                    v += __int_as_float(__builtin_amdgcn_update_dpp(0, __float_as_int(v), 0x112, 0xF, 0xF, true));
+                                    v += __int_as_float(__builtin_amdgcn_update_dpp(0, __float_as_int(v), 0x114, 0xF, 0xF, true));
+                                    v += __int_as_float(__builtin_amdgcn_update_dpp(0, __float_as_int(v), 0x118, 0xF, 0xF, true));
+                                    v += run[e]; y[m][e] = v; run[e] = __shfl(v, fq * 16 + 15); } } }
+#pragma unroll
+                        for (int m = 0; m < 4; ++m) *(f32x4*)(AL + (size_t)(row0 + ai * HALF + m * 16) * 256 + col) = y[m]; } }
+        }
     }
 };
 struct EpiSig {
@@ -272,7 +291,7 @@
 constexpr size_t WS_W1T = 1 * MiB, WS_W1OT = 12 * MiB, WS_WQKVT = 17 * MiB + HMiB, WS_WGAT = 24 * MiB, WS_WGRT = 26 * MiB, WS_WOT = 28 * MiB, WS_W2T = 30 * MiB, WS_W2OT = 41 * MiB,
                  WS_WPGT = 46 * MiB + HMiB, WS_WPPT = 48 * MiB + HMiB;
 constexpr size_t WS_XN = 49 * MiB, WS_XN2 = 82 * MiB, WS_QK = 115 * MiB, WS_V = 148 * MiB, WS_RG = 181 * MiB, WS_AL = 214 * MiB, WS_G = 115 * MiB;
-constexpr size_t WS_RP1 = 230 * MiB + HMiB, WS_RP2 = WS_RP1 + MiB + MiB / 4, WS_RP3 = WS_RP2 + MiB + MiB / 4, WS_COS = WS_RP3 + MiB + MiB / 4, WS_SIN = WS_COS + HMiB, WS_PBF = WS_SIN + HMiB, WS_END = WS_PBF + 9 * MiB;
+constexpr size_t WS_RP1 = 230 * MiB + HMiB, WS_RP2 = WS_RP1 + MiB + MiB / 4, WS_RP3 = WS_RP2 + MiB + MiB / 4, WS_COS = WS_RP3 + MiB + MiB / 4, WS_SIN = WS_COS + HMiB, WS_RT = WS_SIN + 294912, WS_SL = 82 * MiB, WS_LAMB = 244 * MiB, WS_PBF = WS_SIN + HMiB, WS_END = WS_PBF + 9 * MiB;
 static_assert(WS_END <= 256 * MiB, "d_ws map");
 static_assert(WS_G + (size_t)MT * FF * 2 <= WS_AL, "G overlays QK|V|RG only");
 constexpr size_t OUT_YS = (size_t)MP * DM, OUT_GP = OUT_YS + (size_t)MS * DM, OUT_RP = OUT_GP + 262144, OUT_GS = OUT_RP + 262144, OUT_RS = OUT_GS + 4194304;
@@ -368,106 +387,121 @@
     { float* cT = (float*)(ws + WS_COS); float* sT = (float*)(ws + WS_SIN);
       for (int task = gt; task < 2052 * 32; task += NGT) { const int pi = task >> 5, d = task & 31, pos = pi < 2048 ? pi : 16384 + (pi - 2048);
           const float ang = (float)pos * ROPE_FREQ[d]; double t = (double)ang * 0.15915494309189535; t -= __builtin_rint(t); const float tf = (float)t;
-          cT[task] = __builtin_amdgcn_cosf(tf); sT[task] = __builtin_amdgcn_sinf(tf); } }
-}
-
-constexpr int LQ = 72, LO = 136;
-constexpr int S_Q = 0, S_K = 9216, S_KT = 18432, S_VT = 27648, S_P = 46080, S_ST = 55296, S_O = 73728, S_TOT = 91136, S_LAM = 93184, S_PART = 93440;
+          cT[task] = __builtin_amdgcn_cosf(tf); sT[task] = __builtin_amdgcn_sinf(tf); }
+      if (gt < 256) ((float*)(ws + WS_RT))[gt] = (float)((gt & 63) + 1) * ret_lg(gt >> 6); }
+}
+
+constexpr int LQ = 72, LV = 132;
+constexpr int S_Q = 0, S_K = 9216, S_KT = 18432, S_V = 27648, S_P = 44544, S_ST = 53760, S_LAM = 72192, S_PART = 72448;
 #define MFMA16(a, b, c) __builtin_amdgcn_mfma_f32_16x16x32_bf16(a, b, c, 0, 0, 0)
-__device__ __forceinline__ void scan_prompt(LAS unsigned char* lds, int item, const Args& a, int tid) {
-    const int b = item >> 3, hb = item & 7, br = hb >> 2, h = hb & 3;
+#define SBAR() do { asm volatile("s_waitcnt lgkmcnt(0)" ::: "memory"); __builtin_amdgcn_s_barrier(); asm volatile("" ::: "memory"); } while (0)
+__device__ __forceinline__ void scan_p1(LAS unsigned char* lds, int unit, const Args& a, int tid) {
+    const int chain = unit >> 5, ch = unit & 31, b = chain >> 3, hb = chain & 7, br = hb >> 2, h = hb & 3;
     const int lane = tid & 63, w = __builtin_amdgcn_readfirstlane(tid >> 6), fr = lane & 15, fq = lane >> 4;
     unsigned char* ws = a.ws;
-    const bf16* QK = (const bf16*)(ws + WS_QK); const bf16* V = (const bf16*)(ws + WS_V); bf16* RG = (bf16*)(ws + WS_RG); const float* AL = (const float*)(ws + WS_AL);
-    LAS bf16* sQ = (LAS bf16*)(lds + S_Q); LAS bf16* sK = (LAS bf16*)(lds + S_K); LAS bf16* sKT = (LAS bf16*)(lds + S_KT); LAS bf16* sVT = (LAS bf16*)(lds + S_VT);
-    LAS bf16* sP = (LAS bf16*)(lds + S_P); LAS bf16* sST = (LAS bf16*)(lds + S_ST); LAS bf16* sO = (LAS bf16*)(lds + S_O);
-    LAS float* sTOT = (LAS float*)(lds + S_TOT); LAS float* sLAM = (LAS float*)(lds + S_LAM); LAS float* sPART = (LAS float*)(lds + S_PART);
-    const float lg = ret_lg(h);
-    const int qoff = br * 512 + h * 64, koff = qoff + 256, voff = br * 512 + h * 128;
+    const bf16* QK = (const bf16*)(ws + WS_QK); const bf16* V = (const bf16*)(ws + WS_V); const float* AL = (const float*)(ws + WS_AL); const float* RT = (const float*)(ws + WS_RT);
+    bf16* SL = (bf16*)(ws + WS_SL) + (size_t)unit * 8192; float* LB = (float*)(ws + WS_LAMB) + (size_t)unit * 64;
+    LAS bf16* sKT = (LAS bf16*)(lds + S_KT); LAS bf16* sV = (LAS bf16*)(lds + S_V);
+    const int koff = br * 512 + h * 64 + 256, voff = br * 512 + h * 128, bstr = br ? 1 : 256;
+    const size_t row0 = (size_t)b * 2048 + (size_t)ch * 64; const float* bp = br ? RT + h * 64 : AL + row0 * 256 + h * 64 + lane;
+    unsigned short pk[8]; float pb[8]; v4u pv[2];
+#pragma unroll
+    for (int i = 0; i < 8; ++i) { pk[i] = QK[(row0 + w * 8 + i) * 1024 + koff + lane]; pb[i] = bp[(w * 8 + i) * bstr]; }
+    const float ptot = bp[63 * bstr];
+#pragma unroll
+    for (int j = 0; j < 2; ++j) { const int p = tid + j * 512, t = p >> 4, c8 = (p & 15) * 8; pv[j] = *(const v4u*)(V + (row0 + t) * 1024 + voff + c8); }
+#pragma unroll
+    for (int i = 0; i < 8; ++i) { const int t = w * 8 + i; sKT[lane * LQ + t] = (bf16)f2bf(bf2f(pk[i]) * __expf(ptot - pb[i])); }
+    if (w == 0) LB[lane] = __expf(ptot);
+#pragma unroll
+    for (int j = 0; j < 2; ++j) { const int p = tid + j * 512, t = p >> 4, c8 = (p & 15) * 8; typedef unsigned u32x2 __attribute__((ext_vector_type(2)));
+        *(LAS u32x2*)(sV + t * LV + c8) = (u32x2){pv[j].x, pv[j].y}; *(LAS u32x2*)(sV + t * LV + c8 + 4) = (u32x2){pv[j].z, pv[j].w}; }
+    SBAR();
+    bf16x8 bv[2];
+#pragma unroll
+    for (int ks = 0; ks < 2; ++ks)
+#pragma unroll
+        for (int e = 0; e < 8; ++e) bv[ks][e] = (short)sV[(ks * 32 + fq * 8 + e) * LV + w * 16 + fr];
+#pragma unroll
+    for (int dt = 0; dt < 4; ++dt) { f32x4 u = (f32x4){0.f, 0.f, 0.f, 0.f};
+#pragma unroll
+        for (int ks = 0; ks < 2; ++ks) { const bf16x8 y = *(const LAS bf16x8*)(sKT + (dt * 16 + fr) * LQ + ks * 32 + fq * 8); u = MFMA16(bv[ks], y, u); }
+#pragma unroll
+        for (int r = 0; r < 4; ++r) SL[(w * 16 + 4 * fq + r) * 64 + dt * 16 + fr] = (bf16)f2bf(u[r]); }
+    SBAR();
+}
+__device__ __forceinline__ void scan_p2(const Args& a, int task) {
+    const int chain = task >> 10, c = (task >> 3) & 127, dg = task & 7, b = chain >> 3, hb = chain & 7, br = hb >> 2, h = hb & 3;
+    unsigned char* ws = a.ws;
+    bf16* SL = (bf16*)(ws + WS_SL) + (size_t)chain * 32 * 8192 + c * 64 + dg * 8; const float* LB = (const float*)(ws + WS_LAMB) + (size_t)chain * 32 * 64 + dg * 8;
+    f32x4 s0 = (f32x4){0.f, 0.f, 0.f, 0.f}, s1 = s0;
+#pragma unroll 8
+    for (int ch = 0; ch < 32; ++ch) { const v4u uu = *(const v4u*)(SL + (size_t)ch * 8192); const f32x4 l0 = *(const f32x4*)(LB + ch * 64), l1 = *(const f32x4*)(LB + ch * 64 + 4);
+        f32x4 u0, u1; pg8::unpack8(uu, u0, u1);
+        *(v4u*)(SL + (size_t)ch * 8192) = pg8::pack8(s0, s1);
+        s0 = l0 * s0 + u0; s1 = l1 * s1 + u1; }
+    float* so = a.out + (br ? OUT_RP : OUT_GP) + (size_t)(b * 4 + h) * 8192 + (size_t)(dg * 8) * 128 + c;
+#pragma unroll
+    for (int e = 0; e < 4; ++e) { so[e * 128] = s0[e]; so[(e + 4) * 128] = s1[e]; }
+}
+__device__ __forceinline__ void scan_p3(LAS unsigned char* lds, int unit, const Args& a, int tid) {
+    const int chain = unit >> 5, ch = unit & 31, b = chain >> 3, hb = chain & 7, br = hb >> 2, h = hb & 3;
+    const int lane = tid & 63, w = __builtin_amdgcn_readfirstlane(tid >> 6), fr = lane & 15, fq = lane >> 4;
+    unsigned char* ws = a.ws;
+    const bf16* QK = (const bf16*)(ws + WS_QK); const bf16* V = (const bf16*)(ws + WS_V); bf16* RG = (bf16*)(ws + WS_RG); const float* AL = (const float*)(ws + WS_AL); const float* RT = (const float*)(ws + WS_RT);
+    const bf16* SL = (const bf16*)(ws + WS_SL) + (size_t)unit * 8192;
+    LAS bf16* sQ = (LAS bf16*)(lds + S_Q); LAS bf16* sK = (LAS bf16*)(lds + S_K); LAS bf16* sV = (LAS bf16*)(lds + S_V); LAS bf16* sP = (LAS bf16*)(lds + S_P); LAS float* sPART = (LAS float*)(lds + S_PART);
+    const int qoff = br * 512 + h * 64, koff = qoff + 256, voff = br * 512 + h * 128, bstr = br ? 1 : 256;
     const float gnw = (br ? a.in[14] : a.in[13])[h * 128 + w * 16 + fr];
-    f32x4 accS[4];
-#pragma unroll
-    for (int i = 0; i < 4; ++i) accS[i] = (f32x4){0.f, 0.f, 0.f, 0.f};
-    for (int i = tid; i < 128 * LQ / 2; i += 512) ((LAS unsigned*)(lds + S_ST))[i] = 0u;
-    unsigned short pq[8], pk[8]; float pg[8]; v4u pv[2], pr[2];
-#define SCAN_PREFETCH(ch) do { const size_t row0_ = (size_t)b * 2048 + (size_t)(ch) * 64; \
-        _Pragma("unroll") for (int i = 0; i < 8; ++i) { const size_t row = row0_ + w * 8 + i; pq[i] = QK[row * 1024 + qoff + lane]; pk[i] = QK[row * 1024 + koff + lane]; pg[i] = br ? lg : AL[row * 256 + h * 64 + lane]; } \
-        _Pragma("unroll") for (int j = 0; j < 2; ++j) { const int p = tid + j * 512, t = p >> 4, c8 = (p & 15) * 8; pv[j] = *(const v4u*)(V + (row0_ + t) * 1024 + voff + c8); pr[j] = *(const v4u*)(RG + (row0_ + t) * 1024 + voff + c8); } } while (0)
-    SCAN_PREFETCH(0);
-    for (int ch = 0; ch < 32; ++ch) {
-        const size_t row0 = (size_t)b * 2048 + (size_t)ch * 64;
-        float bl[8], qf[8], kf[8]; float run = 0.f;
-#pragma unroll
-        for (int i = 0; i < 8; ++i) { run += pg[i]; bl[i] = run; qf[i] = bf2f(pq[i]); kf[i] = bf2f(pk[i]); }
-        sTOT[w * 64 + lane] = run;
-        __syncthreads();
-        float off = 0.f, tot = 0.f;
-#pragma unroll
-        for (int s = 0; s < 8; ++s) { const float x = sTOT[s * 64 + lane]; tot += x; if (s < w) off += x; }
-#pragma unroll
-        for (int i = 0; i < 8; ++i) { const int t = w * 8 + i; const float bb = off + bl[i];
-            sQ[t * LQ + lane] = (bf16)f2bf(qf[i] * __expf(bb)); sK[t * LQ + lane] = (bf16)f2bf(kf[i] * __expf(-bb)); sKT[lane * LQ + t] = (bf16)f2bf(kf[i] * __expf(tot - bb)); }
-        if (w == 0) sLAM[lane] = __expf(tot);
-#pragma unroll
-        for (int j = 0; j < 2; ++j) { const int p = tid + j * 512, t = p >> 4, c8 = (p & 15) * 8; const v4u x = pv[j];
-            sVT[(c8 + 0) * LQ + t] = (bf16)(x.x & 0xffffu); sVT[(c8 + 1) * LQ + t] = (bf16)(x.x >> 16); sVT[(c8 + 2) * LQ + t] = (bf16)(x.y & 0xffffu); sVT[(c8 + 3) * LQ + t] = (bf16)(x.y >> 16);
-            sVT[(c8 + 4) * LQ + t] = (bf16)(x.z & 0xffffu); sVT[(c8 + 5) * LQ + t] = (bf16)(x.z >> 16); sVT[(c8 + 6) * LQ + t] = (bf16)(x.w & 0xffffu); sVT[(c8 + 7) * LQ + t] = (bf16)(x.w >> 16); }
-        v4u rr[2]; rr[0] = pr[0]; rr[1] = pr[1];
-        if (ch + 1 < 32) SCAN_PREFETCH(ch + 1);
-        __syncthreads();
-        { const int it = w >> 1;
-#pragma unroll
-          for (int jj = 0; jj < 2; ++jj) { const int jt = (w & 1) * 2 + jj; f32x4 p = (f32x4){0.f, 0.f, 0.f, 0.f};
-              if (jt <= it) {
-#pragma unroll
-                  for (int ks = 0; ks < 2; ++ks) { const bf16x8 x = *(const LAS bf16x8*)(sQ + (it * 16 + fr) * LQ + ks * 32 + fq * 8), y = *(const LAS bf16x8*)(sK + (jt * 16 + fr) * LQ + ks * 32 + fq * 8); p = MFMA16(x, y, p); } }
-#pragma unroll
-              for (int r = 0; r < 4; ++r) { const int gi = it * 16 + 4 * fq + r, gj = jt * 16 + fr; sP[gi * LQ + gj] = (bf16)f2bf(gj <= gi ? p[r] : 0.f); } } }
-#pragma unroll
-        for (int dt = 0; dt < 4; ++dt) { const float lam = sLAM[dt * 16 + fr]; accS[dt] = accS[dt] * lam;
-#pragma unroll
-            for (int ks = 0; ks < 2; ++ks) { const bf16x8 x = *(const LAS bf16x8*)(sVT + (w * 16 + fr) * LQ + ks * 32 + fq * 8), y = *(const LAS bf16x8*)(sKT + (dt * 16 + fr) * LQ + ks * 32 + fq * 8); accS[dt] = MFMA16(x, y, accS[dt]); } }
-        __syncthreads();
-        f32x4 accO[4];
-        { bf16x8 bv[2], bs[2];
-#pragma unroll
-          for (int ks = 0; ks < 2; ++ks) { bv[ks] = *(const LAS bf16x8*)(sVT + (w * 16 + fr) * LQ + ks * 32 + fq * 8); bs[ks] = *(const LAS bf16x8*)(sST + (w * 16 + fr) * LQ + ks * 32 + fq * 8); }
-#pragma unroll
-          for (int it = 0; it < 4; ++it) { f32x4 o = (f32x4){0.f, 0.f, 0.f, 0.f};
-#pragma unroll
-              for (int ks = 0; ks < 2; ++ks) { const bf16x8 x = *(const LAS bf16x8*)(sP + (it * 16 + fr) * LQ + ks * 32 + fq * 8); o = MFMA16(x, bv[ks], o); }
-#pragma unroll
-              for (int ks = 0; ks < 2; ++ks) { const bf16x8 x = *(const LAS bf16x8*)(sQ + (it * 16 + fr) * LQ + ks * 32 + fq * 8); o = MFMA16(x, bs[ks], o); }
-              accO[it] = o;
-#pragma unroll
-              for (int r = 0; r < 4; ++r) { float s = o[r] * o[r]; s += __shfl_xor(s, 1); s += __shfl_xor(s, 2); s += __shfl_xor(s, 4); s += __shfl_xor(s, 8); if (fr == 0) sPART[(it * 16 + 4 * fq + r) * 8 + w] = s; } } }
-        __syncthreads();
-#pragma unroll
-        for (int it = 0; it < 4; ++it)
-#pragma unroll
-            for (int r = 0; r < 4; ++r) { const int i = it * 16 + 4 * fq + r; const f32x4 p0 = *(const LAS f32x4*)(sPART + i * 8), p1 = *(const LAS f32x4*)(sPART + i * 8 + 4);
-                const float ss = ((p0[0] + p0[1]) + (p0[2] + p0[3])) + ((p1[0] + p1[1]) + (p1[2] + p1[3])); const float rs = rsqrtf(ss * (1.0f / 128.0f) + 1e-6f);
-                sO[i * LO + w * 16 + fr] = (bf16)f2bf(accO[it][r] * rs * gnw); }
-#pragma unroll
-        for (int dt = 0; dt < 4; ++dt)
-#pragma unroll
-            for (int r = 0; r < 4; ++r) sST[(w * 16 + 4 * fq + r) * LQ + dt * 16 + fr] = (bf16)f2bf(accS[dt][r]);
-        __syncthreads();
-#pragma unroll
-        for (int j = 0; j < 2; ++j) { const int p = tid + j * 512, i = p >> 4, c8 = (p & 15) * 8; const v4u o8 = *(const LAS v4u*)(sO + i * LO + c8); const v4u g8 = rr[j]; v4u w8;
-            w8.x = pk2(__uint_as_float(o8.x << 16) * __uint_as_float(g8.x << 16), __uint_as_float(o8.x & 0xffff0000u) * __uint_as_float(g8.x & 0xffff0000u));
-            w8.y = pk2(__uint_as_float(o8.y << 16) * __uint_as_float(g8.y << 16), __uint_as_float(o8.y & 0xffff0000u) * __uint_as_float(g8.y & 0xffff0000u));
-            w8.z = pk2(__uint_as_float(o8.z << 16) * __uint_as_float(g8.z << 16), __uint_as_float(o8.z & 0xffff0000u) * __uint_as_float(g8.z & 0xffff0000u));
-            w8.w = pk2(__uint_as_float(o8.w << 16) * __uint_as_float(g8.w << 16), __uint_as_float(o8.w & 0xffff0000u) * __uint_as_float(g8.w & 0xffff0000u));
-            *(v4u*)(RG + (row0 + i) * 1024 + voff + c8) = w8; }
-    }
-#undef SCAN_PREFETCH
-    float* so = a.out + (br ? OUT_RP : OUT_GP) + (size_t)(b * 4 + h) * 8192;
-#pragma unroll
-    for (int dt = 0; dt < 4; ++dt)
-#pragma unroll
-        for (int r = 0; r < 4; ++r) so[(dt * 16 + fr) * 128 + w * 16 + 4 * fq + r] = accS[dt][r];
-    __syncthreads();
+    const size_t row0 = (size_t)b * 2048 + (size_t)ch * 64; const float* bp = br ? RT + h * 64 : AL + row0 * 256 + h * 64 + lane;
+    unsigned short pq[8], pk[8], pgt[16]; float pb[8]; v4u pv[2]; bf16x8 bs[2];
+#pragma unroll
+    for (int i = 0; i < 8; ++i) { const size_t row = row0 + w * 8 + i; pq[i] = QK[row * 1024 + qoff + lane]; pk[i] = QK[row * 1024 + koff + lane]; pb[i] = bp[(w * 8 + i) * bstr]; }
+#pragma unroll
+    for (int j = 0; j < 2; ++j) { const int p = tid + j * 512, t = p >> 4, c8 = (p & 15) * 8; pv[j] = *(const v4u*)(V + (row0 + t) * 1024 + voff + c8); }
+#pragma unroll
+    for (int ks = 0; ks < 2; ++ks) bs[ks] = *(const bf16x8*)(SL + (w * 16 + fr) * 64 + ks * 32 + fq * 8);
+#pragma unroll
+    for (int q = 0; q < 16; ++q) pgt[q] = RG[(row0 + (q >> 2) * 16 + 4 * fq + (q & 3)) * 1024 + voff + w * 16 + fr];
+#pragma unroll
+    for (int i = 0; i < 8; ++i) { const int t = w * 8 + i; const float bb = pb[i];
+        sQ[t * LQ + lane] = (bf16)f2bf(bf2f(pq[i]) * __expf(bb)); sK[t * LQ + lane] = (bf16)f2bf(bf2f(pk[i]) * __expf(-bb)); }
+#pragma unroll
+    for (int j = 0; j < 2; ++j) { const int p = tid + j * 512, t = p >> 4, c8 = (p & 15) * 8; typedef unsigned u32x2 __attribute__((ext_vector_type(2)));
+        *(LAS u32x2*)(sV + t * LV + c8) = (u32x2){pv[j].x, pv[j].y}; *(LAS u32x2*)(sV + t * LV + c8 + 4) = (u32x2){pv[j].z, pv[j].w}; }
+    SBAR();
+    { const int it = w >> 1;
+#pragma unroll
+      for (int jj = 0; jj < 2; ++jj) { const int jt = (w & 1) * 2 + jj; f32x4 p = (f32x4){0.f, 0.f, 0.f, 0.f};
+          if (jt <= it) {
+#pragma unroll
+              for (int ks = 0; ks < 2; ++ks) { const bf16x8 x = *(const LAS bf16x8*)(sQ + (it * 16 + fr) * LQ + ks * 32 + fq * 8), y = *(const LAS bf16x8*)(sK + (jt * 16 + fr) * LQ + ks * 32 + fq * 8); p = MFMA16(x, y, p); } }
+#pragma unroll
+          for (int r = 0; r < 4; ++r) { const int gi = it * 16 + 4 * fq + r, gj = jt * 16 + fr; sP[gi * LQ + gj] = (bf16)f2bf(gj <= gi ? p[r] : 0.f); } } }
+    bf16x8 bv[2];
+#pragma unroll
+    for (int ks = 0; ks < 2; ++ks)
+#pragma unroll
+        for (int e = 0; e < 8; ++e) bv[ks][e] = (short)sV[(ks * 32 + fq * 8 + e) * LV + w * 16 + fr];
+    SBAR();
+    f32x4 accO[4];
+#pragma unroll
+    for (int it = 0; it < 4; ++it) { f32x4 o = (f32x4){0.f, 0.f, 0.f, 0.f};
+#pragma unroll
+        for (int ks = 0; ks < 2; ++ks) { const bf16x8 x = *(const LAS bf16x8*)(sP + (it * 16 + fr) * LQ + ks * 32 + fq * 8); o = MFMA16(x, bv[ks], o); }
+#pragma unroll
+        for (int ks = 0; ks < 2; ++ks) { const bf16x8 x = *(const LAS bf16x8*)(sQ + (it * 16 + fr) * LQ + ks * 32 + fq * 8); o = MFMA16(x, bs[ks], o); }
+        accO[it] = o;
+#pragma unroll
+        for (int r = 0; r < 4; ++r) { float s = o[r] * o[r]; s += __shfl_xor(s, 1); s += __shfl_xor(s, 2); s += __shfl_xor(s, 4); s += __shfl_xor(s, 8); if (fr == 0) sPART[(it * 16 + 4 * fq + r) * 8 + w] = s; } }
+    SBAR();
+#pragma unroll
+    for (int it = 0; it < 4; ++it)
+#pragma unroll
+        for (int r = 0; r < 4; ++r) { const int i = it * 16 + 4 * fq + r; const f32x4 p0 = *(const LAS f32x4*)(sPART + i * 8), p1 = *(const LAS f32x4*)(sPART + i * 8 + 4);
+            const float ss = ((p0[0] + p0[1]) + (p0[2] + p0[3])) + ((p1[0] + p1[1]) + (p1[2] + p1[3])); const float rs = rsqrtf(ss * (1.0f / 128.0f) + 1e-6f);
+            RG[(row0 + i) * 1024 + voff + w * 16 + fr] = (bf16)f2bf(accO[it][r] * rs * gnw * bf2f(pgt[it * 4 + r])); }
+    SBAR();
 }
 __device__ __forceinline__ void scan_sample(LAS unsigned char* lds, int item, const Args& a, int tid) {
     const int bs = item >> 3, hb = item & 7, br = hb >> 2, h = hb & 3;
@@ -489,7 +523,7 @@
     if (tid < 256) { const int t = tid >> 6, d = tid & 63; const size_t row = row0 + t; sQ[t * 64 + d] = bf2f(QK[row * 1024 + qoff + d]); sK[t * 64 + d] = bf2f(QK[row * 1024 + koff + d]); sG[t * 64 + d] = br ? ret_lg(h) : AL[row * 256 + h * 64 + d]; }
     { const int t = tid >> 7; sV[t * 128 + c] = bf2f(Vb[(row0 + t) * 1024 + voff + c]); sGT[t * 128 + c] = bf2f(RG[(row0 + t) * 1024 + voff + c]); }
     const float gnc = gn[c];
-    __syncthreads();
+    SBAR();
     if (tid < 64) { const int d = tid; float bc[4]; float run = 0.f;
 #pragma unroll
         for (int t = 0; t < 4; ++t) { run += sG[t * 64 + d]; bc[t] = run; }
@@ -500,7 +534,7 @@
         for (int t = 0; t < 4; ++t)
 #pragma unroll
             for (int j = 0; j < 4; ++j) if (j <= t) { float p = sQ[t * 64 + d] * sK[j * 64 + d] * __expf(bc[t] - bc[j]); p = wave_sum(p); if (d == 0) sPP[t * 4 + j] = p; } }
-    __syncthreads();
+    SBAR();
     { float po[4] = {0.f, 0.f, 0.f, 0.f}; float vj[4];
 #pragma unroll
       for (int j = 0; j < 4; ++j) vj[j] = sV[j * 128 + c];
@@ -514,15 +548,15 @@
           S1[d * 128 + c] = sn; }
 #pragma unroll
       for (int t = 0; t < 4; ++t) sOP[(dq * 4 + t) * 128 + c] = po[t]; }
-    __syncthreads();
+    SBAR();
     { const int t = tid >> 7; float o = (sOP[(0 * 4 + t) * 128 + c] + sOP[(1 * 4 + t) * 128 + c]) + (sOP[(2 * 4 + t) * 128 + c] + sOP[(3 * 4 + t) * 128 + c]);
 #pragma unroll
       for (int j = 0; j < 4; ++j) if (j <= t) o += sPP[t * 4 + j] * sV[j * 128 + c];
       const float ss = wave_sum(o * o); if (lane == 0) sSS[w] = ss;
-      __syncthreads();
+      SBAR();
       const float rs = rsqrtf((sSS[2 * t] + sSS[2 * t + 1]) * (1.0f / 128.0f) + 1e-6f);
       RG[(row0 + t) * 1024 + voff + c] = (bf16)f2bf(o * rs * gnc * sGT[t * 128 + c]); }
-    __syncthreads();
+    SBAR();
 }
 
 #define XB_TMO      128
@@ -633,8 +667,12 @@
         pg8::gemm_phase<pg8::EpiQKV, pg8::StaticOrder, true, true>(lds, g, S, E);
     } SEAM(3);
     if (IN(4)) {
-        if (G >= 128) { if (bx < 64) scan_prompt(lds, bx, args, tid); else for (int it = bx - 64; it < 1024; it += G - 64) scan_sample(lds, it, args, tid); }
-        else { for (int it = bx; it < 64; it += G) scan_prompt(lds, it, args, tid); for (int it = bx; it < 1024; it += G) scan_sample(lds, it, args, tid); }
+        for (int u = bx; u < 2048; u += G) scan_p1(lds, u, args, tid);
+        xcd_barrier(bar);
+        for (int t = bx * (NWAVES * 64) + tid; t < 64 * 1024; t += G * NWAVES * 64) scan_p2(args, t);
+        for (int it = bx; it < 1024; it += G) scan_sample(lds, it, args, tid);
+        xcd_barrier(bar);
+        for (int u = bx; u < 2048; u += G) scan_p3(lds, u, args, tid);
     } SEAM(4);
     if (IN(5)) {
         pg8::StaticOrder S; S.init(MT, DM, G, bx);
```

Result: faster. 1.440 ms (-7.9%).
